# Kernel tuning notes

Hardware: AMD Instinct MI355X
Metric: run time of the kernel (lower is better)

## Reference

```python
"""One inference step of a bidirectional hybrid diffusion / flow-matching trunk (DEPTH layers), run for
(i) a context pass over new requests and (ii) a denoising step over noisy latent tokens, with shared weights.

Layer l (sandwich RMSNorm, adaLN shift/scale/gate from SiLU(cond) @ w_mod[l]):
  even l: one combined input projection -> [bidirectional chunked GLA heads | windowed GQA heads with sink]
          -> concatenated -> one output projection
  odd  l: multi-head latent attention (low-rank q / kv, decoupled 2-D rotary key)
  every l: squared-ReLU MLP (hidden 4*D_MODEL)
Context tokens are modulated by c_ctx and read only context tokens; latent tokens read all context tokens
(and, for GLA, start each direction's scan from that direction's final context state).

Inputs:
  x_prompt       (BATCH, SEQ, D_MODEL)
  x_sample       (DEC_BATCH, DEC_SEQ, D_MODEL)
  state_gla_fwd  (DEC_BATCH, N_AB, H_A, DK_A, DV_A)   final forward context scan state per even layer
  state_gla_bwd  (DEC_BATCH, N_AB, H_A, DK_A, DV_A)   final backward context scan state per even layer
  cache_swa_k    (DEC_BATCH, N_AB, PAST_LEN, KV_B, D_B) context keys of windowed GQA (no rotary)
  cache_swa_v    (DEC_BATCH, N_AB, PAST_LEN, KV_B, D_B) context values of windowed GQA
  cache_mla_ckv  (DEC_BATCH, N_C, PAST_LEN, KV_LORA)  normalised compressed context kv latent per odd layer
  cache_mla_kr   (DEC_BATCH, N_C, PAST_LEN, ROPE_C)   decoupled context key (no rotary) per odd layer
  c              (DEC_BATCH, D_MODEL), c_ctx (D_MODEL,), then weights.
Output tuple:
  (y_prompt (BATCH, SEQ, D_MODEL), y_sample (DEC_BATCH, DEC_SEQ, D_MODEL),
   new_state_gla_fwd (BATCH, N_AB, H_A, DK_A, DV_A), new_state_gla_bwd (BATCH, N_AB, H_A, DK_A, DV_A),
   new_cache_swa_k (BATCH, N_AB, SEQ, KV_B, D_B), new_cache_swa_v (BATCH, N_AB, SEQ, KV_B, D_B),
   new_cache_mla_ckv (BATCH, N_C, SEQ, KV_LORA), new_cache_mla_kr (BATCH, N_C, SEQ, ROPE_C))
"""
import jax
import jax.numpy as jnp
from jax import lax

D_MODEL = 1024
BATCH = 16
SEQ = 256
DEPTH = 4
DEC_BATCH = 2
DEC_SEQ = 1024
PAST_LEN = 512

GRID_W = 64
N_AB = (DEPTH + 1) // 2
N_C = DEPTH // 2
D_FF = 4 * D_MODEL
EPS = 1e-6
ROPE_BASE = 10000.0
Q_BLOCK = 128
H_A = 4
DK_A = D_MODEL // 16
DV_A = D_MODEL // 8
GK_RANK = 16
GATE_NORM = 16.0
GLA_CHUNK = 64
H_B = 8
KV_B = 2
G_B = H_B // KV_B
D_B = 64
WINDOW = 128
WIN_BLOCK = 128
AB_SPLITS = (H_A * DK_A, H_A * DK_A, H_A * DV_A, H_A * DV_A, 2 * GK_RANK, H_B * D_B, KV_B * D_B, KV_B * D_B)
AB_IN = 2 * H_A * DK_A + 2 * H_A * DV_A + 2 * GK_RANK + H_B * D_B + 2 * KV_B * D_B
MIX_AB = H_A * DV_A + H_B * D_B
H_C = 16
NOPE_C = 64
ROPE_C = 32
V_C = 64
Q_LORA = 384
KV_LORA = 256
DOWN_C = Q_LORA + KV_LORA + ROPE_C


def rmsnorm(x, g):
    xf = x.astype(jnp.float32)
    y = xf * lax.rsqrt(jnp.mean(xf * xf, axis=-1, keepdims=True) + EPS)
    return (y * g.astype(jnp.float32)).astype(x.dtype)


def split_last(x, sizes):
    out, o = [], 0
    for s in sizes:
        out.append(x[..., o:o + s])
        o += s
    return out


def rope_2d(x, rows, cols):
    hd = x.shape[-1]
    nf = hd // 4
    inv = ROPE_BASE ** (-jnp.arange(nf, dtype=jnp.float32) / nf)
    ang = jnp.stack([rows[:, None] * inv, cols[:, None] * inv], axis=1)
    ang = ang.reshape((ang.shape[0],) + (1,) * (x.ndim - 3) + (2, nf))
    cos, sin = jnp.cos(ang), jnp.sin(ang)
    xr = x.astype(jnp.float32).reshape(x.shape[:-1] + (2, 2, nf))
    x1, x2 = xr[..., 0, :], xr[..., 1, :]
    out = jnp.stack([x1 * cos - x2 * sin, x1 * sin + x2 * cos], axis=-2)
    return out.reshape(x.shape).astype(x.dtype)


def adaln(cvec, w_mod, b_mod):
    m = jax.nn.silu(cvec) @ w_mod + b_mod
    m = m.reshape(cvec.shape[0], 1, 6, D_MODEL)
    return [m[:, :, i] for i in range(6)]


def pre(x, g, shift, scale):
    return rmsnorm(x, g) * (1 + scale) + shift


def post(x, out, g, gate):
    return x + gate * rmsnorm(out, g)


def sq_relu_mlp(h, w1, w2):
    return jnp.square(jax.nn.relu(h @ w1)) @ w2


def gla_chunked(q, k, v, g, s0):
    B, L, H, _ = q.shape
    dv = v.shape[-1]
    nc = L // GLA_CHUNK

    def chunks(a):
        return a.astype(jnp.float32).reshape(B, nc, GLA_CHUNK, H, a.shape[-1]).transpose(1, 0, 3, 2, 4)

    causal = jnp.tril(jnp.ones((GLA_CHUNK, GLA_CHUNK), dtype=bool))

    def step(s, inp):
        qc, kc, vc, gc = inp
        b = jnp.cumsum(gc, axis=2)
        o_inter = jnp.einsum('bhtd,bhde->bhte', qc * jnp.exp(b), s)
        diff = b[:, :, :, None, :] - b[:, :, None, :, :]
        decay = jnp.exp(jnp.where(causal[:, :, None], diff, -jnp.inf))
        att = jnp.einsum('bhtsd,bhsd->bhts', qc[:, :, :, None, :] * decay, kc)
        o_intra = jnp.einsum('bhts,bhse->bhte', att, vc)
        b_last = b[:, :, -1:, :]
        s_new = jnp.exp(b_last[:, :, 0, :])[..., None] * s + jnp.einsum('bhsd,bhse->bhde', kc * jnp.exp(b_last - b), vc)
        return s_new, o_inter + o_intra

    s_fin, o = lax.scan(step, s0.astype(jnp.float32), (chunks(q), chunks(k), chunks(v), chunks(g)))
    o = o.transpose(1, 0, 3, 2, 4).reshape(B, L, H, dv)
    return o, s_fin


def dense_attn(q, k, v, scale, sink=None):
    B, Lq, KV, G, d = q.shape
    nb = Lq // Q_BLOCK
    qb = q.reshape(B, nb, Q_BLOCK, KV, G, d).transpose(1, 0, 2, 3, 4, 5)

    def block(qblk):
        s = jnp.einsum('bqkgd,bskd->bkgqs', qblk, k).astype(jnp.float32) * scale
        if sink is not None:
            sk = jnp.broadcast_to(sink.astype(jnp.float32).reshape(1, KV, G, 1, 1), s.shape[:-1] + (1,))
            p = jax.nn.softmax(jnp.concatenate([sk, s], axis=-1), axis=-1)[..., 1:]
        else:
            p = jax.nn.softmax(s, axis=-1)
        return jnp.einsum('bkgqs,bskd->bqkgd', p.astype(v.dtype), v)

    o = lax.map(block, qb)
    return o.transpose(1, 0, 2, 3, 4, 5).reshape(B, Lq, KV, G, v.shape[-1])


def banded_attn(q, k, v, k_ctx, v_ctx, scale, sink):
    B, L, KV, G, d = q.shape
    W = WIN_BLOCK
    nb = L // W
    Lc = k_ctx.shape[1]
    qb = q.reshape(B, nb, W, KV, G, d)

    def band(a):
        ap = jnp.pad(a, ((0, 0), (W, W), (0, 0), (0, 0))).reshape(B, nb + 2, W, KV, a.shape[-1])
        return jnp.concatenate([ap[:, :-2], ap[:, 1:-1], ap[:, 2:]], axis=2)

    kb, vb = band(k), band(v)
    qi = jnp.arange(L).reshape(nb, W)
    ki = jnp.arange(nb)[:, None] * W - W + jnp.arange(3 * W)[None, :]
    mask = (ki[:, None, :] >= 0) & (ki[:, None, :] < L) & (jnp.abs(qi[:, :, None] - ki[:, None, :]) <= WINDOW)
    s_loc = jnp.einsum('bnqkgd,bnskd->bnkgqs', qb, kb).astype(jnp.float32) * scale
    s_loc = jnp.where(mask[None, :, None, None], s_loc, -jnp.inf)
    s_ctx = jnp.einsum('bnqkgd,bckd->bnkgqc', qb, k_ctx).astype(jnp.float32) * scale
    s_sink = jnp.broadcast_to(sink.astype(jnp.float32).reshape(1, 1, KV, G, 1, 1), s_ctx.shape[:-1] + (1,))
    p = jax.nn.softmax(jnp.concatenate([s_sink, s_ctx, s_loc], axis=-1), axis=-1)
    p_ctx = p[..., 1:1 + Lc].astype(v.dtype)
    p_loc = p[..., 1 + Lc:].astype(v.dtype)
    o = jnp.einsum('bnkgqc,bckd->bnqkgd', p_ctx, v_ctx) + jnp.einsum('bnkgqs,bnskd->bnqkgd', p_loc, vb)
    return o.reshape(B, L, KV, G, v.shape[-1])


def mixer_ab(h, w_in, w_gk_f, b_gk_f, w_gk_b, b_gk_b, g_gla, sink, w_out, ctx=None, pos=None):
    B, L, _ = h.shape
    q_a, k_a, v_a, g_a, gk_lo, q_b, k_b, v_b = split_last(h @ w_in, AB_SPLITS)
    q_a = q_a.reshape(B, L, H_A, DK_A) * (DK_A ** -0.5)
    k_a = k_a.reshape(B, L, H_A, DK_A)
    v_a = v_a.reshape(B, L, H_A, DV_A)

    def log_decay(lo, w, b):
        return (jax.nn.log_sigmoid((lo @ w + b).astype(jnp.float32)) / GATE_NORM).reshape(B, L, H_A, DK_A)

    ld_f = log_decay(gk_lo[..., :GK_RANK], w_gk_f, b_gk_f)
    ld_b = log_decay(gk_lo[..., GK_RANK:], w_gk_b, b_gk_b)
    if ctx is None:
        s0_f = jnp.zeros((B, H_A, DK_A, DV_A), jnp.float32)
        s0_b = jnp.zeros((B, H_A, DK_A, DV_A), jnp.float32)
    else:
        s0_f, s0_b, k_ctx, v_ctx = ctx
    rev = lambda a: jnp.flip(a, axis=1)
    o_fwd, s_fwd = gla_chunked(q_a, k_a, v_a, ld_f, s0_f)
    o_bwd, s_bwd = gla_chunked(rev(q_a), rev(k_a), rev(v_a), rev(ld_b), s0_b)
    o_gla = (o_fwd + rev(o_bwd)).astype(h.dtype)
    o_gla = rmsnorm(o_gla, g_gla) * jax.nn.silu(g_a.reshape(B, L, H_A, DV_A))

    q_b = q_b.reshape(B, L, H_B, D_B)
    k_b = k_b.reshape(B, L, KV_B, D_B)
    v_b = v_b.reshape(B, L, KV_B, D_B)
    scale = D_B ** -0.5
    sink_g = sink.reshape(KV_B, G_B)
    if ctx is None:
        o_swa = dense_attn(q_b.reshape(B, L, KV_B, G_B, D_B), k_b, v_b, scale, sink_g)
        new = (s_fwd.astype(h.dtype), s_bwd.astype(h.dtype), k_b, v_b)
    else:
        rows, cols = pos
        q_b = rope_2d(q_b, rows, cols)
        k_b = rope_2d(k_b, rows, cols)
        o_swa = banded_attn(q_b.reshape(B, L, KV_B, G_B, D_B), k_b, v_b, k_ctx, v_ctx, scale, sink_g)
        new = None
    out = jnp.concatenate([o_gla.reshape(B, L, H_A * DV_A), o_swa.reshape(B, L, H_B * D_B)], axis=-1) @ w_out
    return out, new


def mla_expand(c_kv, k_rope, w_ukv):
    B, L, _ = c_kv.shape
    kv = (c_kv @ w_ukv).reshape(B, L, H_C, NOPE_C + V_C)
    k = jnp.concatenate([kv[..., :NOPE_C], jnp.broadcast_to(k_rope[:, :, None, :], (B, L, H_C, ROPE_C))], axis=-1)
    return k, kv[..., NOPE_C:]


def mixer_c(h, w_down, g_q, g_kv, w_uq, w_ukv, w_o, ctx=None, pos=None):
    B, L, _ = h.shape
    c_q, c_kv, k_rope = split_last(h @ w_down, (Q_LORA, KV_LORA, ROPE_C))
    q = (rmsnorm(c_q, g_q) @ w_uq).reshape(B, L, H_C, NOPE_C + ROPE_C)
    c_kv = rmsnorm(c_kv, g_kv)
    if ctx is None:
        k, v = mla_expand(c_kv, k_rope, w_ukv)
        new = (c_kv, k_rope)
    else:
        rows, cols = pos
        q = jnp.concatenate([q[..., :NOPE_C], rope_2d(q[..., NOPE_C:], rows, cols)], axis=-1)
        k, v = mla_expand(c_kv, rope_2d(k_rope, rows, cols), w_ukv)
        ckv_ctx, kr_ctx = ctx
        k_c, v_c = mla_expand(ckv_ctx, kr_ctx, w_ukv)
        k = jnp.concatenate([k_c, k], axis=1)
        v = jnp.concatenate([v_c, v], axis=1)
        new = None
    o = dense_attn(q[:, :, :, None, :], k, v, (NOPE_C + ROPE_C) ** -0.5)
    return o.reshape(B, L, H_C * V_C) @ w_o, new


def setup_inputs(seed: int = 0) -> dict:
    key = jax.random.key(seed)
    ks = jax.random.split(key, 32)

    def nrm(k, shape, scale):
        return jax.random.normal(k, shape, jnp.float32) * scale

    return {
        'x_prompt': nrm(ks[0], (BATCH, SEQ, D_MODEL), 1.0),
        'x_sample': nrm(ks[1], (DEC_BATCH, DEC_SEQ, D_MODEL), 1.0),
        'state_gla_fwd': nrm(ks[2], (DEC_BATCH, N_AB, H_A, DK_A, DV_A), 0.5),
        'state_gla_bwd': nrm(ks[3], (DEC_BATCH, N_AB, H_A, DK_A, DV_A), 0.5),
        'cache_swa_k': nrm(ks[4], (DEC_BATCH, N_AB, PAST_LEN, KV_B, D_B), 1.0),
        'cache_swa_v': nrm(ks[5], (DEC_BATCH, N_AB, PAST_LEN, KV_B, D_B), 1.0),
        'cache_mla_ckv': nrm(ks[6], (DEC_BATCH, N_C, PAST_LEN, KV_LORA), 1.0),
        'cache_mla_kr': nrm(ks[7], (DEC_BATCH, N_C, PAST_LEN, ROPE_C), 1.0),
        'c': nrm(ks[8], (DEC_BATCH, D_MODEL), 1.0),
        'c_ctx': nrm(ks[9], (D_MODEL,), 1.0),
        'w_mod': nrm(ks[10], (DEPTH, D_MODEL, 6 * D_MODEL), 0.5 * D_MODEL ** -0.5),
        'b_mod': nrm(ks[11], (DEPTH, 6 * D_MODEL), 0.02),
        'g_norm': 1.0 + nrm(ks[12], (DEPTH, 4, D_MODEL), 0.05),
        'w_ff1': nrm(ks[13], (DEPTH, D_MODEL, D_FF), D_MODEL ** -0.5),
        'w_ff2': nrm(ks[14], (DEPTH, D_FF, D_MODEL), D_FF ** -0.5),
        'w_in_ab': nrm(ks[15], (N_AB, D_MODEL, AB_IN), D_MODEL ** -0.5),
        'w_gk_f': nrm(ks[16], (N_AB, GK_RANK, H_A * DK_A), GK_RANK ** -0.5),
        'b_gk_f': nrm(ks[17], (N_AB, H_A * DK_A), 0.1),
        'w_gk_b': nrm(ks[18], (N_AB, GK_RANK, H_A * DK_A), GK_RANK ** -0.5),
        'b_gk_b': nrm(ks[19], (N_AB, H_A * DK_A), 0.1),
        'g_gla': 1.0 + nrm(ks[20], (N_AB, DV_A), 0.05),
        'swa_sink': nrm(ks[21], (N_AB, H_B), 0.5),
        'w_out_ab': nrm(ks[22], (N_AB, MIX_AB, D_MODEL), MIX_AB ** -0.5),
        'w_mla_down': nrm(ks[23], (N_C, D_MODEL, DOWN_C), D_MODEL ** -0.5),
        'g_mla_q': 1.0 + nrm(ks[24], (N_C, Q_LORA), 0.05),
        'g_mla_kv': 1.0 + nrm(ks[25], (N_C, KV_LORA), 0.05),
        'w_mla_uq': nrm(ks[26], (N_C, Q_LORA, H_C * (NOPE_C + ROPE_C)), Q_LORA ** -0.5),
        'w_mla_ukv': nrm(ks[27], (N_C, KV_LORA, H_C * (NOPE_C + V_C)), KV_LORA ** -0.5),
        'w_mla_o': nrm(ks[28], (N_C, H_C * V_C, D_MODEL), (H_C * V_C) ** -0.5),
    }


def reference(x_prompt, x_sample, state_gla_fwd, state_gla_bwd, cache_swa_k, cache_swa_v, cache_mla_ckv,
              cache_mla_kr, c, c_ctx, w_mod, b_mod, g_norm, w_ff1, w_ff2, w_in_ab, w_gk_f, b_gk_f, w_gk_b,
              b_gk_b, g_gla, swa_sink, w_out_ab, w_mla_down, g_mla_q, g_mla_kv, w_mla_uq, w_mla_ukv, w_mla_o):
    n_rows = x_sample.shape[1] // GRID_W
    rows = jnp.repeat(jnp.arange(n_rows, dtype=jnp.float32), GRID_W)
    cols = jnp.tile(jnp.arange(GRID_W, dtype=jnp.float32), n_rows)
    pos = (rows, cols)

    xp, xs = x_prompt, x_sample
    st_f, st_b, sk, sv, ckv, ckr = [], [], [], [], [], []
    for l in range(DEPTH):
        mp = adaln(c_ctx[None, :], w_mod[l], b_mod[l])
        ms = adaln(c, w_mod[l], b_mod[l])
        g = g_norm[l]
        hp = pre(xp, g[0], mp[0], mp[1])
        hs = pre(xs, g[0], ms[0], ms[1])
        i = l // 2
        if l % 2 == 0:
            wts = (w_in_ab[i], w_gk_f[i], b_gk_f[i], w_gk_b[i], b_gk_b[i], g_gla[i], swa_sink[i], w_out_ab[i])
            op, (s_f, s_b, k_c, v_c) = mixer_ab(hp, *wts)
            os_, _ = mixer_ab(hs, *wts, ctx=(state_gla_fwd[:, i], state_gla_bwd[:, i], cache_swa_k[:, i], cache_swa_v[:, i]), pos=pos)
            st_f.append(s_f)
            st_b.append(s_b)
            sk.append(k_c)
            sv.append(v_c)
        else:
            wts = (w_mla_down[i], g_mla_q[i], g_mla_kv[i], w_mla_uq[i], w_mla_ukv[i], w_mla_o[i])
            op, (c_kv, k_r) = mixer_c(hp, *wts)
            os_, _ = mixer_c(hs, *wts, ctx=(cache_mla_ckv[:, i], cache_mla_kr[:, i]), pos=pos)
            ckv.append(c_kv)
            ckr.append(k_r)
        xp = post(xp, op, g[1], mp[2])
        xs = post(xs, os_, g[1], ms[2])
        xp = post(xp, sq_relu_mlp(pre(xp, g[2], mp[3], mp[4]), w_ff1[l], w_ff2[l]), g[3], mp[5])
        xs = post(xs, sq_relu_mlp(pre(xs, g[2], ms[3], ms[4]), w_ff1[l], w_ff2[l]), g[3], ms[5])

    new_state_gla_fwd = jnp.stack(st_f, axis=1)
    new_state_gla_bwd = jnp.stack(st_b, axis=1)
    new_cache_swa_k = jnp.stack(sk, axis=1)
    new_cache_swa_v = jnp.stack(sv, axis=1)
    new_cache_mla_ckv = jnp.stack(ckv, axis=1)
    new_cache_mla_kr = jnp.stack(ckr, axis=1)
    return (xp, xs, new_state_gla_fwd, new_state_gla_bwd, new_cache_swa_k, new_cache_swa_v, new_cache_mla_ckv, new_cache_mla_kr)
```

## Files before the change

### kernel.hip

```cpp
#include <hip/hip_runtime.h>
#include <hip/hip_cooperative_groups.h>
#include <cstdio>
#include <cstdint>
namespace cg = cooperative_groups;

#ifndef MK_ONE_LAUNCH
#define MK_ONE_LAUNCH 1
#endif

#define LAS __attribute__((address_space(3)))
#define GAS __attribute__((address_space(1)))
typedef unsigned short bf16_t;
typedef short bf16x8 __attribute__((ext_vector_type(8)));
typedef float f32x4 __attribute__((ext_vector_type(4)));
typedef float f32x2 __attribute__((ext_vector_type(2)));
typedef unsigned u32x4 __attribute__((ext_vector_type(4)));
typedef unsigned u32x2 __attribute__((ext_vector_type(2)));

constexpr int D = 1024, TP = 4096, TS = 2048, T = TP + TS, FF = 4096;
constexpr int NPROJ = 2336, NPROJ_PAD = 2560, NDOWN = 672, NDOWN_PAD = 768;
constexpr int C_QA = 0, C_KA = 256, C_VA = 512, C_GA = 1024, C_LO = 1536, C_QB = 1568, C_KB = 2080, C_VB = 2208;
constexpr float EPS = 1e-6f;
constexpr int NTHREADS = 512, NWAVES = 8;
constexpr int LDS_BYTES = 147456;

constexpr size_t O_X = 0, O_SF = 6291456, O_SB = 7340032, O_CK = 8388608, O_CV = 9437184, O_CKV = 10485760, O_CKR = 12582912;

constexpr size_t MiB = 1u << 20;
constexpr size_t WS_WFF1 = 0, WS_WFF2 = 32 * MiB, WS_WIN = 64 * MiB, WS_WOUT = 74 * MiB, WS_WDOWN = 78 * MiB, WS_WUQ = 81 * MiB,
                 WS_WUKV = 84 * MiB, WS_WO = 86 * MiB, WS_MOD = 90 * MiB, WS_TAB = 91 * MiB, WS_CSK = 92 * MiB, WS_CSV = 93 * MiB,
                 WS_H = 94 * MiB, WS_MIX = 106 * MiB, WS_OUT = 118 * MiB, WS_U = 166 * MiB, WS_PROJ = 214 * MiB, WS_CTL = 250 * MiB;
constexpr size_t CTL_BYTES = 16384;
constexpr size_t WS_LOC = WS_U, WS_DEC = WS_U + 24 * MiB;
constexpr size_t WS_Q = WS_U, WS_KVX = WS_U + 18 * MiB;
constexpr size_t WS_DOWN = WS_PROJ, WS_CQ = WS_PROJ + 18 * MiB, WS_CKV = WS_PROJ + 23 * MiB, WS_KR = WS_PROJ + 27 * MiB;
constexpr size_t OUT_SPLIT = (size_t)T * D;
constexpr size_t DOWN_SPLIT = (WS_DOWN - WS_OUT) / 4;

__device__ __forceinline__ unsigned f2bf(float f) { unsigned u = __builtin_bit_cast(unsigned, f); return (u + 0x7fffu + ((u >> 16) & 1u)) >> 16; }
__device__ __forceinline__ unsigned pk2(float lo, float hi) { return f2bf(lo) | (f2bf(hi) << 16); }
__device__ __forceinline__ float bf2f(unsigned short b) { return __builtin_bit_cast(float, (unsigned)b << 16); }
__device__ __forceinline__ float bflo(unsigned w) { return __builtin_bit_cast(float, w << 16); }
__device__ __forceinline__ float bfhi(unsigned w) { return __builtin_bit_cast(float, w & 0xffff0000u); }
__device__ __forceinline__ void unpack8(const u32x4 v, float* f) {
    f[0] = bflo(v.x); f[1] = bfhi(v.x); f[2] = bflo(v.y); f[3] = bfhi(v.y); f[4] = bflo(v.z); f[5] = bfhi(v.z); f[6] = bflo(v.w); f[7] = bfhi(v.w);
}
__device__ __forceinline__ u32x4 pack8(const float* f) { u32x4 o; o.x = pk2(f[0], f[1]); o.y = pk2(f[2], f[3]); o.z = pk2(f[4], f[5]); o.w = pk2(f[6], f[7]); return o; }
__device__ __forceinline__ float wave_sum(float v) {
#pragma unroll
    for (int o = 1; o < 64; o <<= 1) v += __shfl_xor(v, o);
    return v;
}
__device__ __forceinline__ float xor16_max(float x) { const unsigned u = __builtin_bit_cast(unsigned, x); auto r = __builtin_amdgcn_permlane16_swap(u, u, false, false); return fmaxf(__builtin_bit_cast(float, (unsigned)r[0]), __builtin_bit_cast(float, (unsigned)r[1])); }
__device__ __forceinline__ float xor32_max(float x) { const unsigned u = __builtin_bit_cast(unsigned, x); auto r = __builtin_amdgcn_permlane32_swap(u, u, false, false); return fmaxf(__builtin_bit_cast(float, (unsigned)r[0]), __builtin_bit_cast(float, (unsigned)r[1])); }
__device__ __forceinline__ float xor16_add(float x) { const unsigned u = __builtin_bit_cast(unsigned, x); auto r = __builtin_amdgcn_permlane16_swap(u, u, false, false); return __builtin_bit_cast(float, (unsigned)r[0]) + __builtin_bit_cast(float, (unsigned)r[1]); }
__device__ __forceinline__ float xor32_add(float x) { const unsigned u = __builtin_bit_cast(unsigned, x); auto r = __builtin_amdgcn_permlane32_swap(u, u, false, false); return __builtin_bit_cast(float, (unsigned)r[0]) + __builtin_bit_cast(float, (unsigned)r[1]); }
__device__ __forceinline__ unsigned cvtpk(float lo, float hi) { unsigned r; asm volatile("v_cvt_pk_bf16_f32 %0, %1, %2" : "=v"(r) : "v"(lo), "v"(hi)); return r; }
__device__ __forceinline__ float silu_f(float x) { return x / (1.f + __expf(-x)); }

namespace pg8 {
constexpr int BM = 256, BK = 64, HALF = 128, HTB = HALF * BK * 2, NXCD = 8, WGM = 8;
__host__ __device__ __forceinline__ int lds_byte(int r, int c) { const int st = (r >> 4) * 2 + (c >> 5), rr = r & 15, cc = c & 31, ob = rr * 64 + cc * 2; return st * 1024 + (ob ^ (((ob >> 9) & 1) << 5)); }
__host__ __device__ __forceinline__ void stage_rc(int b, int& R, int& C) { const int st = b / 1024, sb = b % 1024, swz = sb ^ (((sb >> 9) & 1) << 5); R = (st >> 1) * 16 + swz / 64; C = (st & 1) * 32 + (swz % 64) / 2; }
__host__ __device__ __forceinline__ int perm32(int rho) { const int n = rho >> 4, i = rho & 15; return 8 * (i >> 2) + 4 * n + (i & 3); }

struct Unit { int pm, pn; };
struct Gemm { const bf16_t* A; const bf16_t* Bt; int M, N, K, lda, ldb, npn, a_split; };

struct StaticOrder {
    int nM, nN, nwg, G, c;
    __device__ void init(int M, int N, int G_, int c_) { nM = M / BM; nN = N / BM; nwg = nM * nN; G = G_; c = c_; }
    __device__ bool next(int i, Unit& u) const {
        const long L = (long)i * G + c; if (L >= nwg) return false;
        int wgid = (int)L; { const int q = nwg / NXCD, r = nwg % NXCD, xcd = wgid % NXCD, off = wgid / NXCD; wgid = (xcd < r ? xcd * (q + 1) : r * (q + 1) + (xcd - r) * q) + off; }
        const int nig = WGM * nN, gid = wgid / nig, fm = gid * WGM, gsz = (nM - fm) < WGM ? (nM - fm) : WGM;
        u.pm = fm + ((wgid % nig) % gsz); u.pn = (wgid % nig) / gsz; return true;
    }
};

__device__ __forceinline__ unsigned cvt_pk_bf16(float lo, float hi) { unsigned r; asm volatile("v_cvt_pk_bf16_f32 %0, %1, %2" : "=v"(r) : "v"(lo), "v"(hi)); return r; }

template <int ACT  > struct EpiBf16 {
    static constexpr bool PERM = true;
    bf16_t* O; int ldc;
    __device__ __forceinline__ void operator()(const f32x4 (&acc)[2][2][4][2], const Unit& u, int wr, int wc, int fr, int fq) const {
        const int row0 = u.pm * BM + wr * 64 + fr, col0 = u.pn * BM + wc * 32 + 8 * fq;
#pragma unroll
        for (int ai = 0; ai < 2; ++ai)
#pragma unroll
            for (int m = 0; m < 4; ++m) { __builtin_amdgcn_sched_barrier(0); bf16_t* rowp = O + (size_t)(row0 + ai * HALF + m * 16) * ldc + col0;
#pragma unroll
                for (int bj = 0; bj < 2; ++bj) { f32x4 v0 = acc[ai][bj][m][0], v1 = acc[ai][bj][m][1];
                    if (ACT == 1) {
#pragma unroll
                        for (int j = 0; j < 4; ++j) { float a = fmaxf(v0[j], 0.f), b = fmaxf(v1[j], 0.f); v0[j] = a * a; v1[j] = b * b; } }
                    u32x4 w; w.x = cvt_pk_bf16(v0[0], v0[1]); w.y = cvt_pk_bf16(v0[2], v0[3]); w.z = cvt_pk_bf16(v1[0], v1[1]); w.w = cvt_pk_bf16(v1[2], v1[3]);
                    *(u32x4*)(rowp + bj * HALF) = w; } }
    }
};
struct EpiProj {
    static constexpr bool PERM = true;
    bf16_t* O; float* outp; int li;
    __device__ __forceinline__ void operator()(const f32x4 (&acc)[2][2][4][2], const Unit& u, int wr, int wc, int fr, int fq) const {
        const int row0 = u.pm * BM + wr * 64 + fr, col0 = u.pn * BM + wc * 32 + 8 * fq;
#pragma unroll
        for (int ai = 0; ai < 2; ++ai)
#pragma unroll
            for (int m = 0; m < 4; ++m) { __builtin_amdgcn_sched_barrier(0); const int row = row0 + ai * HALF + m * 16; bf16_t* rowp = O + (size_t)row * NPROJ_PAD + col0;
#pragma unroll
                for (int bj = 0; bj < 2; ++bj) { const f32x4 v0 = acc[ai][bj][m][0], v1 = acc[ai][bj][m][1];
                    u32x4 w; w.x = cvt_pk_bf16(v0[0], v0[1]); w.y = cvt_pk_bf16(v0[2], v0[3]); w.z = cvt_pk_bf16(v1[0], v1[1]); w.w = cvt_pk_bf16(v1[2], v1[3]);
                    *(u32x4*)(rowp + bj * HALF) = w;
                    const int col = col0 + bj * HALF;
                    if (row < TP && col >= C_KB && col < NPROJ) {
                        const int b = row >> 8, t = row & 255;
                        float* dst = outp + ((col < C_VB) ? (O_CK - C_KB) : (O_CV - C_VB)) + ((size_t)((b * 2 + li) * 256 + t)) * 128 + col;
                        *(f32x4*)dst = v0; *(f32x4*)(dst + 4) = v1; } } }
    }
};
struct EpiSplitBf16 {
    static constexpr bool PERM = true;
    bf16_t* O; int ldc; int npn; size_t split_stride;
    __device__ __forceinline__ void operator()(const f32x4 (&acc)[2][2][4][2], const Unit& u, int wr, int wc, int fr, int fq) const {
        const int s = u.pn / npn, pn = u.pn - s * npn;
        bf16_t* base = O + (size_t)s * split_stride;
        const int row0 = u.pm * BM + wr * 64 + fr, col0 = pn * BM + wc * 32 + 8 * fq;
#pragma unroll
        for (int ai = 0; ai < 2; ++ai)
#pragma unroll
            for (int m = 0; m < 4; ++m) { __builtin_amdgcn_sched_barrier(0); bf16_t* rowp = base + (size_t)(row0 + ai * HALF + m * 16) * ldc + col0;
#pragma unroll
                for (int bj = 0; bj < 2; ++bj) { const f32x4 v0 = acc[ai][bj][m][0], v1 = acc[ai][bj][m][1];
                    u32x4 w; w.x = cvt_pk_bf16(v0[0], v0[1]); w.y = cvt_pk_bf16(v0[2], v0[3]); w.z = cvt_pk_bf16(v1[0], v1[1]); w.w = cvt_pk_bf16(v1[2], v1[3]);
                    *(u32x4*)(rowp + bj * HALF) = w; } }
    }
};
struct EpiF32 {
    static constexpr bool PERM = true;
    float* O; int ldc; int npn; size_t split_stride;
    __device__ __forceinline__ void operator()(const f32x4 (&acc)[2][2][4][2], const Unit& u, int wr, int wc, int fr, int fq) const {
        const int s = u.pn / npn, pn = u.pn - s * npn;
        float* base = O + (size_t)s * split_stride;
        const int row0 = u.pm * BM + wr * 64 + fr, col0 = pn * BM + wc * 32 + 8 * fq;
#pragma unroll
        for (int ai = 0; ai < 2; ++ai)
#pragma unroll
            for (int m = 0; m < 4; ++m) { __builtin_amdgcn_sched_barrier(0); float* rowp = base + (size_t)(row0 + ai * HALF + m * 16) * ldc + col0;
#pragma unroll
                for (int bj = 0; bj < 2; ++bj) { *(f32x4*)(rowp + bj * HALF) = acc[ai][bj][m][0]; *(f32x4*)(rowp + bj * HALF + 4) = acc[ai][bj][m][1]; } }
    }
};

template <class Epi, class Sched>
__device__ __forceinline__ void gemm_phase(LAS unsigned char* lds, const Gemm g, const Sched& S, const Epi& E, const int tid) {
    const int wid = __builtin_amdgcn_readfirstlane(tid >> 6), lane = tid & 63, wr = wid >> 2, wc = wid & 3, fr = lane & 15, fq = lane >> 4;
    const int K = g.K, nt = K / BK;
    unsigned voffA[2], voffB[2];
#pragma unroll
    for (int i = 0; i < 2; ++i) { int R, C; stage_rc(tid * 16 + i * 8192, R, C); const int Rb = Epi::PERM ? ((R & ~31) + perm32(R & 31)) : R;
        voffA[i] = (unsigned)(R * g.lda + C) * 2u; voffB[i] = (unsigned)(Rb * g.ldb + C) * 2u; }
    const size_t kstep = (size_t)(BK * 2);
    const size_t hstepA = (size_t)HALF * g.lda * 2, hstepB = (size_t)HALF * g.ldb * 2;
    const size_t tstepA = 2 * hstepA, tstepB = 2 * hstepB;
    const unsigned ldsw = (unsigned)wid * 1024u;
    const int aoff = lds_byte(wr * 64 + fr, fq * 8), boff = lds_byte(wc * 32 + fr, fq * 8);
#define PG8_SA(b, h) (((b) * 2 + (h)) * HTB)
#define PG8_SB(b, h) ((4 + (b) * 2 + (h)) * HTB)
#define PG8_STAGE(bufoff, gbase, voff) do { _Pragma("unroll") for (int _i = 0; _i < 2; ++_i) \
        __builtin_amdgcn_global_load_lds((const unsigned*)((const char*)(gbase) + (voff)[_i]), (LAS unsigned*)(lds + (bufoff) + ldsw + _i * 8192), 16, 0, 0); } while (0)
#define PG8_LDA(dst, b, h) do { _Pragma("unroll") for (int m = 0; m < 4; ++m) _Pragma("unroll") for (int k = 0; k < 2; ++k) dst[m][k] = *(const LAS bf16x8*)(lds + PG8_SA(b, h) + aoff + m * 2048 + k * 1024); } while (0)
#define PG8_LDB(dst, b, h) do { _Pragma("unroll") for (int n = 0; n < 2; ++n) _Pragma("unroll") for (int k = 0; k < 2; ++k) dst[n][k] = *(const LAS bf16x8*)(lds + PG8_SB(b, h) + boff + n * 2048 + k * 1024); } while (0)
#define PG8_MMA(ai, bj, At, Bt) do { __builtin_amdgcn_s_setprio(1); _Pragma("unroll") for (int m = 0; m < 4; ++m) _Pragma("unroll") for (int n = 0; n < 2; ++n) _Pragma("unroll") for (int k = 0; k < 2; ++k) \
        acc[ai][bj][m][n] = __builtin_amdgcn_mfma_f32_16x16x32_bf16(Bt[n][k], At[m][k], acc[ai][bj][m][n], 0, 0, 0); __builtin_amdgcn_s_setprio(0); } while (0)
#define PG8_WAIT_V(n) asm volatile("s_waitcnt vmcnt(" #n ")" ::: "memory")
#define PG8_WAIT_L(n) asm volatile("s_waitcnt lgkmcnt(" #n ")" ::: "memory")
#define PG8_BAR __builtin_amdgcn_s_barrier()
#define PG8_SCHED __builtin_amdgcn_sched_barrier(0)
#define PG8_UA(u) ((const char*)g.A + (size_t)(u).pm * tstepA + (size_t)((u).pn / g.npn) * (size_t)g.a_split * 2)
#define PG8_UB(u) ((const char*)g.Bt + (size_t)(u).pn * tstepB)
    Unit cur, nxt; int ui = 0;
    if (!S.next(0, cur)) return;
    f32x4 acc[2][2][4][2];
#pragma unroll
    for (int a = 0; a < 2; ++a)
#pragma unroll
        for (int b = 0; b < 2; ++b)
#pragma unroll
            for (int m = 0; m < 4; ++m)
#pragma unroll
                for (int n = 0; n < 2; ++n) acc[a][b][m][n] = (f32x4){0.f, 0.f, 0.f, 0.f};
    bf16x8 At[4][2], B0[2][2], B1[2][2];
    const char* cA = PG8_UA(cur); const char* cB = PG8_UB(cur);
    PG8_STAGE(PG8_SB(0, 0), cB, voffB); PG8_STAGE(PG8_SB(0, 1), cB + hstepB, voffB); PG8_STAGE(PG8_SA(0, 0), cA, voffA); PG8_STAGE(PG8_SA(0, 1), cA + hstepA, voffA);
    if (wr == 1) PG8_BAR;
    PG8_WAIT_V(2); PG8_BAR;
    PG8_STAGE(PG8_SB(1, 0), cB + kstep, voffB); PG8_STAGE(PG8_SA(1, 0), cA + kstep, voffA); PG8_STAGE(PG8_SB(1, 1), cB + hstepB + kstep, voffB);
    PG8_WAIT_V(6); PG8_BAR;
    for (;;) {
        const bool has_next = S.next(ui + 1, nxt);
        const char* nA = has_next ? PG8_UA(nxt) : cA; const char* nB = has_next ? PG8_UB(nxt) : cB;
        for (int t = 0; t < nt; t += 2) {
            const bool last = (t == nt - 2);
            const char* a1 = cA + (size_t)(t + 1) * kstep;
            const char* a2 = last ? nA : cA + (size_t)(t + 2) * kstep; const char* b2 = last ? nB : cB + (size_t)(t + 2) * kstep;
            const char* a3 = a2 + kstep; const char* b3 = b2 + kstep;
            PG8_LDB(B0, 0, 0); PG8_LDB(B1, 0, 1); PG8_SCHED; PG8_LDA(At, 0, 0); PG8_STAGE(PG8_SA(1, 1), a1 + hstepA, voffA);
            PG8_WAIT_V(8); PG8_WAIT_L(0); PG8_BAR; PG8_MMA(0, 0, At, B0); PG8_MMA(0, 1, At, B1); PG8_BAR; PG8_SCHED;
            PG8_LDA(At, 0, 1); PG8_STAGE(PG8_SB(0, 0), b2, voffB); PG8_STAGE(PG8_SB(0, 1), b2 + hstepB, voffB); PG8_STAGE(PG8_SA(0, 0), a2, voffA);
            PG8_WAIT_V(8); PG8_WAIT_L(0); PG8_BAR; PG8_MMA(1, 0, At, B0); PG8_MMA(1, 1, At, B1); PG8_BAR; PG8_SCHED;
            PG8_LDB(B0, 1, 0); PG8_LDB(B1, 1, 1); PG8_SCHED; PG8_LDA(At, 1, 0); PG8_STAGE(PG8_SA(0, 1), a2 + hstepA, voffA);
            PG8_WAIT_V(8); PG8_WAIT_L(0); PG8_BAR; PG8_MMA(0, 0, At, B0); PG8_MMA(0, 1, At, B1); PG8_BAR; PG8_SCHED;
            PG8_LDA(At, 1, 1); PG8_STAGE(PG8_SB(1, 0), b3, voffB); PG8_STAGE(PG8_SB(1, 1), b3 + hstepB, voffB); PG8_STAGE(PG8_SA(1, 0), a3, voffA);
            PG8_WAIT_V(8); PG8_WAIT_L(0); PG8_BAR; PG8_MMA(1, 0, At, B0); PG8_MMA(1, 1, At, B1); PG8_BAR; PG8_SCHED;
        }
        if (wr == 0) PG8_BAR;
        E(acc, cur, wr, wc, fr, fq);
        if (!has_next) break;
#pragma unroll
        for (int a = 0; a < 2; ++a)
#pragma unroll
            for (int b = 0; b < 2; ++b)
#pragma unroll
                for (int m = 0; m < 4; ++m)
#pragma unroll
                    for (int n = 0; n < 2; ++n) acc[a][b][m][n] = (f32x4){0.f, 0.f, 0.f, 0.f};
        cur = nxt; cA = nA; cB = nB; ++ui;
        if (wr == 1) PG8_BAR;
    }
    PG8_WAIT_V(0);
    PG8_BAR;
#undef PG8_SA
#undef PG8_SB
#undef PG8_STAGE
#undef PG8_LDA
#undef PG8_LDB
#undef PG8_MMA
#undef PG8_WAIT_V
#undef PG8_WAIT_L
#undef PG8_BAR
#undef PG8_SCHED
#undef PG8_UA
#undef PG8_UB
}
}

struct Args { const float* in[29]; float* out; unsigned char* ws; int ph_lo, ph_hi; };
struct Ctx { unsigned char* ws; float* out; int z, tid, bid, G; };

#define MFMA16(a, b, c) __builtin_amdgcn_mfma_f32_16x16x32_bf16((a), (b), (c), 0, 0, 0)

__device__ __forceinline__ void transpose_item(const float* W, int K, int N, bf16_t* WT, int npad, int ksub, LAS float* scr, int item, int lane) {
    const int nblk = N / 32, kb = item / nblk, nb = item % nblk, k0 = 64 * kb, n0 = 32 * nb;
#pragma unroll 8
    for (int i = 0; i < 32; ++i) { const int kk = 2 * i + (lane >> 5); scr[kk * 33 + (lane & 31)] = W[(size_t)(k0 + kk) * N + n0 + (lane & 31)]; }
    asm volatile("s_waitcnt lgkmcnt(0)" ::: "memory");
    const int c = lane & 7;
    const int ks = k0 / ksub, kin = k0 - ks * ksub;
    bf16_t* dbase = WT + (size_t)ks * npad * ksub + kin + 8 * c;
#pragma unroll
    for (int j = 0; j < 4; ++j) { const int n = (lane >> 3) + 8 * j; const LAS float* s = scr + (8 * c) * 33 + n;
        u32x4 o; o.x = pk2(s[0 * 33], s[1 * 33]); o.y = pk2(s[2 * 33], s[3 * 33]); o.z = pk2(s[4 * 33], s[5 * 33]); o.w = pk2(s[6 * 33], s[7 * 33]);
        *(u32x4*)(dbase + (size_t)(n0 + n) * ksub) = o; }
    asm volatile("s_waitcnt lgkmcnt(0)" ::: "memory");
}

struct MatDesc { const float* W; bf16_t* WT; int K, N, npad, ksub, items; };
__device__ __forceinline__ MatDesc get_mat(const Args& a, const Ctx& cx, int mi) {
    MatDesc m; unsigned char* ws = cx.ws;
    if (mi < 4)       { m.W = (a.in[13] + cx.z) + (size_t)mi * D * FF; m.WT = (bf16_t*)(ws + WS_WFF1) + (size_t)mi * FF * D; m.K = D; m.N = FF; m.npad = FF; m.ksub = D; }
    else if (mi < 8)  { const int l = mi - 4; m.W = (a.in[14] + cx.z) + (size_t)l * FF * D; m.WT = (bf16_t*)(ws + WS_WFF2) + (size_t)l * FF * D; m.K = FF; m.N = D; m.npad = D; m.ksub = FF / 2; }
    else if (mi < 10) { const int i = mi - 8; m.W = (a.in[15] + cx.z) + (size_t)i * D * NPROJ; m.WT = (bf16_t*)(ws + WS_WIN) + (size_t)i * NPROJ_PAD * D; m.K = D; m.N = NPROJ; m.npad = NPROJ_PAD; m.ksub = D; }
    else if (mi < 12) { const int i = mi - 10; m.W = (a.in[22] + cx.z) + (size_t)i * D * D; m.WT = (bf16_t*)(ws + WS_WOUT) + (size_t)i * D * D; m.K = D; m.N = D; m.npad = D; m.ksub = D / 2; }
    else if (mi < 14) { const int i = mi - 12; m.W = (a.in[23] + cx.z) + (size_t)i * D * NDOWN; m.WT = (bf16_t*)(ws + WS_WDOWN) + (size_t)i * NDOWN_PAD * D; m.K = D; m.N = NDOWN; m.npad = NDOWN_PAD; m.ksub = D / 2; }
    else if (mi < 16) { const int i = mi - 14; m.W = (a.in[26] + cx.z) + (size_t)i * 384 * 1536; m.WT = (bf16_t*)(ws + WS_WUQ) + (size_t)i * 1536 * 384; m.K = 384; m.N = 1536; m.npad = 1536; m.ksub = 384; }
    else if (mi < 18) { const int i = mi - 16; m.W = (a.in[27] + cx.z) + (size_t)i * 256 * 2048; m.WT = (bf16_t*)(ws + WS_WUKV) + (size_t)i * 2048 * 256; m.K = 256; m.N = 2048; m.npad = 2048; m.ksub = 256; }
    else              { const int i = mi - 18; m.W = (a.in[28] + cx.z) + (size_t)i * D * D; m.WT = (bf16_t*)(ws + WS_WO) + (size_t)i * D * D; m.K = D; m.N = D; m.npad = D; m.ksub = D / 2; }
    m.items = (m.K / 64) * (m.N / 32);
    return m;
}

__device__ __forceinline__ void prologue(const Args& a, const Ctx& cx, LAS unsigned char* lds) {
    const int tid = cx.tid, lane = tid & 63, wave = tid >> 6, G = cx.G, bid = cx.bid;
    unsigned char* ws = cx.ws;
    {
        LAS float* sc = (LAS float*)lds;
        LAS float* red = (LAS float*)(lds + 12288);
        for (int i = tid; i < 3 * D; i += NTHREADS) { const int g = i >> 10, k = i & 1023; const float v = (g == 0) ? (a.in[9] + cx.z)[k] : (a.in[8] + cx.z)[(g - 1) * D + k]; sc[i] = silu_f(v); }
        __syncthreads();
        float* MOD = (float*)(ws + WS_MOD);
        for (int it = bid; it < 4 * 48; it += G) {
            const int l = it / 48, jb = it % 48, jq = tid & 31, kg = tid >> 5, j = jb * 128 + jq * 4;
            const float* wp = (a.in[10] + cx.z) + ((size_t)l * D + kg * 64) * 6144 + j;
            f32x4 a0 = {0.f, 0.f, 0.f, 0.f}, a1 = a0, a2 = a0;
#pragma unroll 8
            for (int k = 0; k < 64; ++k) { const f32x4 w = *(const f32x4*)(wp + (size_t)k * 6144); const int kk = kg * 64 + k;
                a0 += w * sc[kk]; a1 += w * sc[D + kk]; a2 += w * sc[2 * D + kk]; }
#pragma unroll
            for (int e = 0; e < 4; ++e) { red[(kg * 3 + 0) * 128 + jq * 4 + e] = a0[e]; red[(kg * 3 + 1) * 128 + jq * 4 + e] = a1[e]; red[(kg * 3 + 2) * 128 + jq * 4 + e] = a2[e]; }
            __syncthreads();
            if (tid < 384) { const int g = tid >> 7, jj = tid & 127; float s = 0.f;
#pragma unroll
                for (int q = 0; q < 16; ++q) s += red[(q * 3 + g) * 128 + jj];
                MOD[((size_t)l * 3 + g) * 6144 + jb * 128 + jj] = s + (a.in[11] + cx.z)[(size_t)l * 6144 + jb * 128 + jj]; }
            __syncthreads();
        }
    }
    __syncthreads();
    {
        LAS float* scr = (LAS float*)(lds + wave * 16384);
        const int gw = bid * NWAVES + wave, NGW = G * NWAVES;
        int base = 0;
        for (int mi = 0; mi < 20; ++mi) {
            const MatDesc m = get_mat(a, cx, mi);
            int first = (gw - base) % NGW; if (first < 0) first += NGW;
            for (int it = first; it < m.items; it += NGW) transpose_item(m.W, m.K, m.N, m.WT, m.npad, m.ksub, scr, it, lane);
            base += m.items;
        }
    }
    {
        const size_t gt = (size_t)bid * NTHREADS + tid, NGT = (size_t)G * NTHREADS;
        for (int i = 0; i < 2; ++i) {
            u32x4* z1 = (u32x4*)((bf16_t*)(ws + WS_WIN) + (size_t)i * NPROJ_PAD * D + (size_t)NPROJ * D);
            for (size_t x = gt; x < (size_t)(NPROJ_PAD - NPROJ) * D / 8; x += NGT) z1[x] = (u32x4){0u, 0u, 0u, 0u};
            for (int ks = 0; ks < 2; ++ks) {
                u32x4* z2 = (u32x4*)((bf16_t*)(ws + WS_WDOWN) + (size_t)i * NDOWN_PAD * D + (size_t)ks * NDOWN_PAD * (D / 2) + (size_t)NDOWN * (D / 2));
                for (size_t x = gt; x < (size_t)(NDOWN_PAD - NDOWN) * (D / 2) / 8; x += NGT) z2[x] = (u32x4){0u, 0u, 0u, 0u}; }
        }
        f32x2* tab64 = (f32x2*)(ws + WS_TAB); f32x2* tab32 = tab64 + 64 * 16;
        for (size_t x = gt; x < 64 * 16; x += NGT) { const int pos = (int)x >> 4, f = (int)x & 15; const float inv = powf(10000.f, -(float)f / 16.f); const float ang = (float)pos * inv; tab64[x] = (f32x2){cosf(ang), sinf(ang)}; }
        for (size_t x = gt; x < 64 * 8; x += NGT) { const int pos = (int)x >> 3, f = (int)x & 7; const float inv = powf(10000.f, -(float)f / 8.f); const float ang = (float)pos * inv; tab32[x] = (f32x2){cosf(ang), sinf(ang)}; }
        bf16_t* csk = (bf16_t*)(ws + WS_CSK); bf16_t* csv = (bf16_t*)(ws + WS_CSV);
        for (size_t x = gt; x < (size_t)2 * 2 * 512 * 128 / 4; x += NGT) {
            const size_t e = x * 4; const int b = (int)(e / (2 * 65536)), i = (int)(e / 65536) & 1; const size_t r = e % 65536;
            const size_t d = ((size_t)(i * 2 + b)) * 65536 + r;
            const f32x4 k = *(const f32x4*)((a.in[4] + cx.z) + e), v = *(const f32x4*)((a.in[5] + cx.z) + e);
            *(u32x2*)(csk + d) = (u32x2){pk2(k[0], k[1]), pk2(k[2], k[3])};
            *(u32x2*)(csv + d) = (u32x2){pk2(v[0], v[1]), pk2(v[2], v[3])};
        }
    }
}

__device__ __forceinline__ int mod_group(int r) { return r < TP ? 0 : 1 + ((r - TP) >> 10); }

__device__ __forceinline__ void pre_rows(const Args& a, const Ctx& cx, int l) {
    const int lane = cx.tid & 63, gw = cx.bid * NWAVES + (cx.tid >> 6), NGW = cx.G * NWAVES;
    const float* MOD = (const float*)(cx.ws + WS_MOD) + (size_t)l * 3 * 6144;
    const float* gA = (a.in[12] + cx.z) + (size_t)l * 4 * D;
    bf16_t* H = (bf16_t*)(cx.ws + WS_H);
    for (int r = gw; r < T; r += NGW) {
        const float* xr = (r < TP) ? (a.in[0] + cx.z) + (size_t)r * D : (a.in[1] + cx.z) + (size_t)(r - TP) * D;
        const float* m = MOD + (size_t)mod_group(r) * 6144;
        f32x4 v[4]; float s = 0.f;
#pragma unroll
        for (int j = 0; j < 4; ++j) { v[j] = *(const f32x4*)(xr + lane * 4 + 256 * j); s += v[j][0] * v[j][0] + v[j][1] * v[j][1] + v[j][2] * v[j][2] + v[j][3] * v[j][3]; }
        f32x4 vg[4], vsh[4], vsc[4];
#pragma unroll
        for (int j = 0; j < 4; ++j) { const int c = lane * 4 + 256 * j; vg[j] = *(const f32x4*)(gA + c); vsh[j] = *(const f32x4*)(m + c); vsc[j] = *(const f32x4*)(m + D + c); }
        const float rstd = rsqrtf(wave_sum(s) * (1.f / D) + EPS);
#pragma unroll
        for (int j = 0; j < 4; ++j) { const int c = lane * 4 + 256 * j;
            const f32x4 g = vg[j], sh = vsh[j], scl = vsc[j];
            const f32x4 h = v[j] * rstd * g * (scl + 1.f) + sh;
            *(u32x2*)(H + (size_t)r * D + c) = (u32x2){pk2(h[0], h[1]), pk2(h[2], h[3])}; }
    }
}

__device__ __forceinline__ void post_rows(const Args& a, const Ctx& cx, bool x_from_input, const float* gate_base  , const float* gB,
                                          bool has_next, const float* gC, const float* shift_base, const float* scale_base, bool dry) {
    constexpr int RB = 3;
    const int lane = cx.tid & 63, gw = cx.bid * NWAVES + (cx.tid >> 6), NGW = cx.G * NWAVES;
    const bf16_t* OUT = (const bf16_t*)(cx.ws + WS_OUT);
    bf16_t* H = dry ? (bf16_t*)(cx.ws + WS_U + 24 * MiB) : (bf16_t*)(cx.ws + WS_H);
    float* xout = dry ? (float*)(cx.ws + WS_U) : cx.out;
    for (int rb = gw * RB; rb < T; rb += NGW * RB) {
        f32x4 o[RB][4], x[RB][4]; float s[RB], s2[RB]; size_t mg[RB];
        const size_t mg0 = (size_t)mod_group(rb < T ? rb : T - 1) * 6144;
        f32x4 vgB[4], vgt[4];
#pragma unroll
        for (int j = 0; j < 4; ++j) { const int c = lane * 4 + 256 * j; vgB[j] = *(const f32x4*)(gB + c); vgt[j] = *(const f32x4*)(gate_base + mg0 + c); }
#pragma unroll
        for (int q = 0; q < RB; ++q) { const int r = (rb + q < T) ? rb + q : T - 1;
            const float* xr = x_from_input ? ((r < TP) ? (a.in[0] + cx.z) + (size_t)r * D : (a.in[1] + cx.z) + (size_t)(r - TP) * D) : cx.out + (size_t)r * D;
            mg[q] = (size_t)mod_group(r) * 6144;
#pragma unroll
            for (int j = 0; j < 4; ++j) { const int c = lane * 4 + 256 * j;
                { const u32x2 p0 = *(const u32x2*)(OUT + (size_t)r * D + c), p1 = *(const u32x2*)(OUT + OUT_SPLIT + (size_t)r * D + c);
                  o[q][j] = (f32x4){bflo(p0.x) + bflo(p1.x), bfhi(p0.x) + bfhi(p1.x), bflo(p0.y) + bflo(p1.y), bfhi(p0.y) + bfhi(p1.y)}; }
                x[q][j] = *(const f32x4*)(xr + c); } }
#pragma unroll
        for (int q = 0; q < RB; ++q) { float t = 0.f;
#pragma unroll
            for (int j = 0; j < 4; ++j) t += o[q][j][0] * o[q][j][0] + o[q][j][1] * o[q][j][1] + o[q][j][2] * o[q][j][2] + o[q][j][3] * o[q][j][3];
            s[q] = t; }
#pragma unroll
        for (int off = 1; off < 64; off <<= 1) {
#pragma unroll
            for (int q = 0; q < RB; ++q) s[q] += __shfl_xor(s[q], off); }
#pragma unroll
        for (int q = 0; q < RB; ++q) { const int r = rb + q; const float rstd = rsqrtf(s[q] * (1.f / D) + EPS); float t = 0.f;
            const bool same = (mg[q] == mg0);
#pragma unroll
            for (int j = 0; j < 4; ++j) { const int c = lane * 4 + 256 * j;
                const f32x4 gt = same ? vgt[j] : *(const f32x4*)(gate_base + mg[q] + c);
                x[q][j] = x[q][j] + gt * (o[q][j] * rstd * vgB[j]);
                if (r < T) *(f32x4*)(xout + (size_t)r * D + c) = x[q][j];
                t += x[q][j][0] * x[q][j][0] + x[q][j][1] * x[q][j][1] + x[q][j][2] * x[q][j][2] + x[q][j][3] * x[q][j][3]; }
            s2[q] = t; }
        if (has_next) {
            f32x4 vgC[4], vsh[4], vsc[4];
#pragma unroll
            for (int j = 0; j < 4; ++j) { const int c = lane * 4 + 256 * j; vgC[j] = *(const f32x4*)(gC + c); vsh[j] = *(const f32x4*)(shift_base + mg0 + c); vsc[j] = *(const f32x4*)(scale_base + mg0 + c); }
#pragma unroll
            for (int off = 1; off < 64; off <<= 1) {
#pragma unroll
                for (int q = 0; q < RB; ++q) s2[q] += __shfl_xor(s2[q], off); }
#pragma unroll
            for (int q = 0; q < RB; ++q) { const int r = rb + q; const float rstd2 = rsqrtf(s2[q] * (1.f / D) + EPS);
                const bool same = (mg[q] == mg0);
#pragma unroll
                for (int j = 0; j < 4; ++j) { const int c = lane * 4 + 256 * j;
                    const f32x4 sh = same ? vsh[j] : *(const f32x4*)(shift_base + mg[q] + c), scl = same ? vsc[j] : *(const f32x4*)(scale_base + mg[q] + c);
                    const f32x4 h = x[q][j] * rstd2 * vgC[j] * (scl + 1.f) + sh;
                    if (r < T) *(u32x2*)(H + (size_t)r * D + c) = (u32x2){pk2(h[0], h[1]), pk2(h[2], h[3])}; } }
        }
    }
}

__device__ __forceinline__ void mla_mid(const Args& a, const Ctx& cx, int i) {
    constexpr int RB = 3;
    const int lane = cx.tid & 63, gw = cx.bid * NWAVES + (cx.tid >> 6), NGW = cx.G * NWAVES;
    const float* DOWN = (const float*)(cx.ws + WS_OUT);
    bf16_t* CQ = (bf16_t*)(cx.ws + WS_CQ); bf16_t* CKV = (bf16_t*)(cx.ws + WS_CKV); bf16_t* KR = (bf16_t*)(cx.ws + WS_KR);
    const float* gq = (a.in[24] + cx.z) + (size_t)i * 384; const float* gkv = (a.in[25] + cx.z) + (size_t)i * 256;
    const f32x2* tab32 = (const f32x2*)(cx.ws + WS_TAB) + 64 * 16;
    for (int r = T + gw; r < T + 1024; r += NGW) {
        const int rr = r - T, b = rr >> 9, j = rr & 511;
        const float* src = (a.in[6] + cx.z) + ((size_t)((b * 2 + i) * 512 + j)) * 256;
        float v[4];
#pragma unroll
        for (int q = 0; q < 4; ++q) v[q] = src[lane + 64 * q];
        const float kr = (lane < 32) ? (a.in[7] + cx.z)[((size_t)((b * 2 + i) * 512 + j)) * 32 + lane] : 0.f;
#pragma unroll
        for (int q = 0; q < 4; ++q) CKV[(size_t)r * 256 + lane + 64 * q] = (bf16_t)f2bf(v[q]);
        if (lane < 32) KR[(size_t)r * 32 + lane] = (bf16_t)f2bf(kr);
    }
    for (int rb = gw * RB; rb < T; rb += NGW * RB) {
        float q[RB][6], kv[RB][4], kr[RB], ot[RB], sq[RB], sk[RB], vq[6], vk[4];
#pragma unroll
        for (int j = 0; j < 6; ++j) vq[j] = gq[lane + 64 * j];
#pragma unroll
        for (int j = 0; j < 4; ++j) vk[j] = gkv[lane + 64 * j];
#pragma unroll
        for (int u = 0; u < RB; ++u) { const int r = (rb + u < T) ? rb + u : T - 1; const float* dr = DOWN + (size_t)r * NDOWN_PAD;
#pragma unroll
            for (int j = 0; j < 6; ++j) q[u][j] = dr[lane + 64 * j] + dr[DOWN_SPLIT + lane + 64 * j];
#pragma unroll
            for (int j = 0; j < 4; ++j) kv[u][j] = dr[384 + lane + 64 * j] + dr[DOWN_SPLIT + 384 + lane + 64 * j];
            kr[u] = dr[640 + (lane & 31)] + dr[DOWN_SPLIT + 640 + (lane & 31)];
            ot[u] = dr[640 + ((lane & 31) ^ 8)] + dr[DOWN_SPLIT + 640 + ((lane & 31) ^ 8)]; }
#pragma unroll
        for (int u = 0; u < RB; ++u) { float s = 0.f, t = 0.f;
#pragma unroll
            for (int j = 0; j < 6; ++j) s += q[u][j] * q[u][j];
#pragma unroll
            for (int j = 0; j < 4; ++j) t += kv[u][j] * kv[u][j];
            sq[u] = s; sk[u] = t; }
#pragma unroll
        for (int off = 1; off < 64; off <<= 1) {
#pragma unroll
            for (int u = 0; u < RB; ++u) { sq[u] += __shfl_xor(sq[u], off); sk[u] += __shfl_xor(sk[u], off); } }
#pragma unroll
        for (int u = 0; u < RB; ++u) { const int r = rb + u; if (r >= T) continue;
            const float rq = rsqrtf(sq[u] * (1.f / 384.f) + EPS), rk = rsqrtf(sk[u] * (1.f / 256.f) + EPS);
#pragma unroll
            for (int j = 0; j < 6; ++j) CQ[(size_t)r * 384 + lane + 64 * j] = (bf16_t)f2bf(q[u][j] * rq * vq[j]);
#pragma unroll
            for (int j = 0; j < 4; ++j) { const float v = kv[u][j] * rk * vk[j]; CKV[(size_t)r * 256 + lane + 64 * j] = (bf16_t)f2bf(v);
                if (r < TP) { const int b = r >> 8, t = r & 255; cx.out[O_CKV + ((size_t)((b * 2 + i) * 256 + t)) * 256 + lane + 64 * j] = v; } }
            if (lane < 32) {
                if (r < TP) { const int b = r >> 8, t = r & 255; cx.out[O_CKR + ((size_t)((b * 2 + i) * 256 + t)) * 32 + lane] = kr[u]; KR[(size_t)r * 32 + lane] = (bf16_t)f2bf(kr[u]); }
                else {
                    const int t = (r - TP) & 1023, half = lane >> 4, p = (lane >> 3) & 1, f = lane & 7, pos = half ? (t & 63) : (t >> 6);
                    const f32x2 cs = tab32[pos * 8 + f];
                    const float v = p ? (ot[u] * cs[1] + kr[u] * cs[0]) : (kr[u] * cs[0] - ot[u] * cs[1]);
                    KR[(size_t)r * 32 + lane] = (bf16_t)f2bf(v);
                }
            }
        }
    }
}

struct KSeg { const bf16_t* K; int kstride; const bf16_t* K2; int k2stride; const bf16_t* V; int vstride; int k_lo, k_hi; int rope; int mask; };
struct AttnArgs { const bf16_t* Q; int qstride; int qpos0; int qrope  ; int nseg; KSeg seg0, seg1;
                  float m0, l0, scale; bf16_t* O; int ostride; const f32x2* tab64; const f32x2* tab32; };

__device__ __forceinline__ u32x4 rope8(const u32x4 own, const u32x4 partner, int p, const f32x2* tab) {
    float a[8], b[8], o[8]; unpack8(own, a); unpack8(partner, b);
#pragma unroll
    for (int e = 0; e < 8; ++e) { const f32x2 cs = tab[e]; o[e] = p ? (b[e] * cs[1] + a[e] * cs[0]) : (a[e] * cs[0] - b[e] * cs[1]); }
    return pack8(o);
}

template <int DQK>
__device__ __forceinline__ void attn_unit(LAS unsigned char* lds, const AttnArgs& A, const int tid) {
    constexpr int KT = 64;
    constexpr int QS = DQK + 8, VS = KT + 8, NCH = DQK / 8, NKS = DQK / 32, KCH = KT * NCH, KPT = (KCH + NTHREADS - 1) / NTHREADS, VPT = KT / 64, NT = KT / 16;
    LAS bf16_t* Qs = (LAS bf16_t*)lds;
    LAS bf16_t* Ks = Qs + 128 * QS;
    LAS bf16_t* VT = Ks + 2 * KT * QS;
    const int lane = tid & 63, w = tid >> 6, fr = lane & 15, fq = lane >> 4;
    const int n0 = (A.seg0.k_hi - A.seg0.k_lo) / KT, n1 = (A.nseg > 1) ? ((A.seg1.k_hi - A.seg1.k_lo) / KT) : 0, ntiles = n0 + n1;
    int kkey[KPT], kch[KPT];
#pragma unroll
    for (int i = 0; i < KPT; ++i) { const int c = tid + i * NTHREADS; kkey[i] = c / NCH; kch[i] = c % NCH; }
    const int vkey = tid & 63, vch = tid >> 6;
    u32x4 kr[KPT], kp[KPT], vr[VPT]; int pf_kt = 0, pf_rope = 0, pf_mask = 0;
#define ATT_PREFETCH(j) do { const bool s0_ = (j) < n0; const KSeg S = s0_ ? A.seg0 : A.seg1; const int kt = s0_ ? (A.seg0.k_lo + KT * (j)) : (A.seg1.k_lo + KT * ((j) - n0)); \
        _Pragma("unroll") for (int i = 0; i < KPT; ++i) if (tid + i * NTHREADS < KCH) { const int d0 = kch[i] * 8; \
            if (DQK == 96 && kch[i] >= 8) kr[i] = *(const u32x4*)(S.K2 + (size_t)(kt + kkey[i]) * S.k2stride + (d0 - 64)); \
            else { const bf16_t* src = S.K + (size_t)(kt + kkey[i]) * S.kstride; kr[i] = *(const u32x4*)(src + d0); if (DQK == 64 && S.rope) kp[i] = *(const u32x4*)(src + (d0 ^ 16)); } } \
        _Pragma("unroll") for (int i = 0; i < VPT; ++i) vr[i] = *(const u32x4*)(S.V + (size_t)(kt + vkey + 64 * i) * S.vstride + vch * 8); \
        pf_kt = kt; pf_rope = S.rope; pf_mask = S.mask; } while (0)
#define ATT_WRITE(buf) do { LAS bf16_t* Kb = Ks + (buf) * KT * QS; LAS bf16_t* Vb = VT + (buf) * 64 * VS; \
        _Pragma("unroll") for (int i = 0; i < KPT; ++i) if (tid + i * NTHREADS < KCH) { u32x4 v = kr[i]; \
            if (DQK == 64 && pf_rope) { const int t = pf_kt + kkey[i], ch = kch[i], half = ch >> 2, p = (ch >> 1) & 1, f0 = (ch & 1) * 8, pos = half ? (t & 63) : (t >> 6); v = rope8(v, kp[i], p, A.tab64 + pos * 16 + f0); } \
            *(LAS u32x4*)(Kb + kkey[i] * QS + kch[i] * 8) = v; } \
        _Pragma("unroll") for (int i = 0; i < VPT; ++i) { LAS bf16_t* dst = Vb + (vch * 8) * VS + vkey + 64 * i; const u32x4 v = vr[i]; \
          dst[0 * VS] = (bf16_t)(v.x & 0xffff); dst[1 * VS] = (bf16_t)(v.x >> 16); dst[2 * VS] = (bf16_t)(v.y & 0xffff); dst[3 * VS] = (bf16_t)(v.y >> 16); \
          dst[4 * VS] = (bf16_t)(v.z & 0xffff); dst[5 * VS] = (bf16_t)(v.z >> 16); dst[6 * VS] = (bf16_t)(v.w & 0xffff); dst[7 * VS] = (bf16_t)(v.w >> 16); } } while (0)
    ATT_PREFETCH(0);
    __syncthreads();
    for (int c = tid; c < 128 * NCH; c += NTHREADS) {
        const int qi = c / NCH, ch = c % NCH, d0 = ch * 8;
        const bf16_t* src = A.Q + (size_t)qi * A.qstride;
        u32x4 v = *(const u32x4*)(src + d0);
        const int t = A.qpos0 + qi;
        if (A.qrope == 1) { const int half = ch >> 2, p = (ch >> 1) & 1, f0 = (ch & 1) * 8, pos = half ? (t & 63) : (t >> 6);
            const u32x4 pv = *(const u32x4*)(src + (d0 ^ 16)); v = rope8(v, pv, p, A.tab64 + pos * 16 + f0); }
        else if (A.qrope == 2 && ch >= 8) { const int c2 = ch - 8, half = c2 >> 1, p = c2 & 1, pos = half ? (t & 63) : (t >> 6);
            const u32x4 pv = *(const u32x4*)(src + 64 + ((c2 ^ 1) * 8)); v = rope8(v, pv, p, A.tab32 + pos * 8); }
        *(LAS u32x4*)(Qs + qi * QS + d0) = v;
    }
    ATT_WRITE(0);
    int cur_kt = pf_kt, cur_mask = pf_mask;
    if (ntiles > 1) ATT_PREFETCH(1);
    __syncthreads();
    bf16x8 Qf[NKS];
#pragma unroll
    for (int ks = 0; ks < NKS; ++ks) Qf[ks] = *(const LAS bf16x8*)(Qs + (w * 16 + fr) * QS + ks * 32 + fq * 8);
    const float scl2 = A.scale * 1.4426950408889634f;
    float m = (A.m0 > -1e29f) ? A.m0 * 1.4426950408889634f : A.m0, l = (fq == 0) ? A.l0 : 0.f;
    f32x4 Oa[4];
#pragma unroll
    for (int dt = 0; dt < 4; ++dt) Oa[dt] = (f32x4){0.f, 0.f, 0.f, 0.f};
    const int qp = A.qpos0 + w * 16 + fr;
    for (int j = 0; j < ntiles; ++j) {
        const LAS bf16_t* Kb = Ks + (j & 1) * KT * QS; const LAS bf16_t* Vb = VT + (j & 1) * 64 * VS;
        f32x4 st[NT];
#pragma unroll
        for (int nt = 0; nt < NT; ++nt) { st[nt] = (f32x4){0.f, 0.f, 0.f, 0.f};
#pragma unroll
            for (int ks = 0; ks < NKS; ++ks) { const bf16x8 kf = *(const LAS bf16x8*)(Kb + (nt * 16 + fr) * QS + ks * 32 + fq * 8); st[nt] = MFMA16(kf, Qf[ks], st[nt]); } }
        float mx = -1e30f;
#pragma unroll
        for (int nt = 0; nt < NT; ++nt)
#pragma unroll
            for (int jj = 0; jj < 4; ++jj) { float sc = st[nt][jj] * scl2;
                if (cur_mask) { const int kpos = cur_kt + nt * 16 + fq * 4 + jj; const int dd = qp - kpos; if (dd > 128 || dd < -128) sc = -1e30f; }
                st[nt][jj] = sc; mx = fmaxf(mx, sc); }
        mx = xor16_max(mx); mx = xor32_max(mx);
        const float mn = fmaxf(m, mx), alpha = __builtin_amdgcn_exp2f(m - mn);
        float rs = 0.f;
#pragma unroll
        for (int nt = 0; nt < NT; ++nt)
#pragma unroll
            for (int jj = 0; jj < 4; ++jj) { const float pe = __builtin_amdgcn_exp2f(st[nt][jj] - mn); st[nt][jj] = pe; rs += pe; }
        l = l * alpha + rs; m = mn;
#pragma unroll
        for (int dt = 0; dt < 4; ++dt) Oa[dt] = Oa[dt] * alpha;
#pragma unroll
        for (int kk = 0; kk < KT / 32; ++kk) {
            u32x4 pb; pb.x = cvtpk(st[2 * kk][0], st[2 * kk][1]); pb.y = cvtpk(st[2 * kk][2], st[2 * kk][3]); pb.z = cvtpk(st[2 * kk + 1][0], st[2 * kk + 1][1]); pb.w = cvtpk(st[2 * kk + 1][2], st[2 * kk + 1][3]);
            const bf16x8 pf = __builtin_bit_cast(bf16x8, pb);
#pragma unroll
            for (int dt = 0; dt < 4; ++dt) {
                const LAS bf16_t* vp = Vb + (dt * 16 + fr) * VS + 32 * kk + fq * 4;
                const u32x2 v0 = *(const LAS u32x2*)vp, v1 = *(const LAS u32x2*)(vp + 16);
                const u32x4 vv = {v0.x, v0.y, v1.x, v1.y};
                Oa[dt] = MFMA16(__builtin_bit_cast(bf16x8, vv), pf, Oa[dt]);
            }
        }
        if (j + 1 < ntiles) { ATT_WRITE((j + 1) & 1); cur_kt = pf_kt; cur_mask = pf_mask; if (j + 2 < ntiles) ATT_PREFETCH(j + 2); }
        __syncthreads();
    }
#undef ATT_PREFETCH
#undef ATT_WRITE
    l = xor16_add(l); l = xor32_add(l);
    const float inv = 1.f / l;
    bf16_t* op = A.O + (size_t)(w * 16 + fr) * A.ostride + fq * 4;
#pragma unroll
    for (int dt = 0; dt < 4; ++dt) *(u32x2*)(op + dt * 16) = (u32x2){pk2(Oa[dt][0] * inv, Oa[dt][1] * inv), pk2(Oa[dt][2] * inv, Oa[dt][3] * inv)};
}

__device__ __forceinline__ void swa_unit(const Args& a, const Ctx& cx, LAS unsigned char* lds, int i, int u) {
    const bf16_t* PROJ = (const bf16_t*)(cx.ws + WS_PROJ); bf16_t* MIX = (bf16_t*)(cx.ws + WS_MIX);
    AttnArgs A;
    A.tab64 = (const f32x2*)(cx.ws + WS_TAB); A.tab32 = A.tab64 + 64 * 16;
    A.qstride = NPROJ_PAD; A.ostride = D; A.scale = 0.125f; A.l0 = 1.f;
    if (u < 128) {
        const int b = u >> 6, hq = (u >> 3) & 7, qt = u & 7, kv = hq >> 2, row0 = TP + b * 1024, q0 = qt * 128;
        A.Q = PROJ + (size_t)(row0 + q0) * NPROJ_PAD + C_QB + hq * 64; A.qpos0 = q0; A.qrope = 1; A.nseg = 2;
        A.m0 = (a.in[21] + cx.z)[i * 8 + hq];
        const bf16_t* csk = (const bf16_t*)(cx.ws + WS_CSK) + ((size_t)(i * 2 + b)) * 65536 + kv * 64;
        const bf16_t* csv = (const bf16_t*)(cx.ws + WS_CSV) + ((size_t)(i * 2 + b)) * 65536 + kv * 64;
        A.seg0 = KSeg{csk, 128, nullptr, 0, csv, 128, 0, 512, 0, 0};
        const int lo = q0 - 128 < 0 ? 0 : q0 - 128, hi = q0 + 256 > 1024 ? 1024 : q0 + 256;
        A.seg1 = KSeg{PROJ + (size_t)row0 * NPROJ_PAD + C_KB + kv * 64, NPROJ_PAD, nullptr, 0, PROJ + (size_t)row0 * NPROJ_PAD + C_VB + kv * 64, NPROJ_PAD, lo, hi, 1, 1};
        A.O = MIX + (size_t)(row0 + q0) * D + 512 + hq * 64;
    } else {
        const int v = u - 128, b = v >> 4, hq = (v >> 1) & 7, qt = v & 1, kv = hq >> 2, row0 = b * 256, q0 = qt * 128;
        A.Q = PROJ + (size_t)(row0 + q0) * NPROJ_PAD + C_QB + hq * 64; A.qpos0 = q0; A.qrope = 0; A.nseg = 1;
        A.m0 = (a.in[21] + cx.z)[i * 8 + hq];
        A.seg0 = KSeg{PROJ + (size_t)row0 * NPROJ_PAD + C_KB + kv * 64, NPROJ_PAD, nullptr, 0, PROJ + (size_t)row0 * NPROJ_PAD + C_VB + kv * 64, NPROJ_PAD, 0, 256, 0, 0};
        A.seg1 = A.seg0;
        A.O = MIX + (size_t)(row0 + q0) * D + 512 + hq * 64;
    }
    attn_unit<64>(lds, A, cx.tid);
}

__device__ __forceinline__ void mla_unit(const Args& a, const Ctx& cx, LAS unsigned char* lds, int u) {
    const bf16_t* Q = (const bf16_t*)(cx.ws + WS_Q); const bf16_t* KVX = (const bf16_t*)(cx.ws + WS_KVX); const bf16_t* KR = (const bf16_t*)(cx.ws + WS_KR);
    bf16_t* MIX = (bf16_t*)(cx.ws + WS_MIX);
    AttnArgs A;
    A.tab64 = (const f32x2*)(cx.ws + WS_TAB); A.tab32 = A.tab64 + 64 * 16;
    A.qstride = 1536; A.ostride = D; A.scale = 0.10206207261596577f; A.l0 = 0.f; A.m0 = -1e30f;
    if (u < 256) {
        const int b = u >> 7, h = (u >> 3) & 15, qt = u & 7, row0 = TP + b * 1024, q0 = qt * 128, crow0 = T + b * 512;
        A.Q = Q + (size_t)(row0 + q0) * 1536 + h * 96; A.qpos0 = q0; A.qrope = 2; A.nseg = 2;
        A.seg0 = KSeg{KVX + (size_t)crow0 * 2048 + h * 128, 2048, KR + (size_t)crow0 * 32, 32, KVX + (size_t)crow0 * 2048 + h * 128 + 64, 2048, 0, 512, 0, 0};
        A.seg1 = KSeg{KVX + (size_t)row0 * 2048 + h * 128, 2048, KR + (size_t)row0 * 32, 32, KVX + (size_t)row0 * 2048 + h * 128 + 64, 2048, 0, 1024, 0, 0};
        A.O = MIX + (size_t)(row0 + q0) * D + h * 64;
    } else {
        const int v = u - 256, b = v >> 5, h = (v >> 1) & 15, qt = v & 1, row0 = b * 256, q0 = qt * 128;
        A.Q = Q + (size_t)(row0 + q0) * 1536 + h * 96; A.qpos0 = q0; A.qrope = 0; A.nseg = 1;
        A.seg0 = KSeg{KVX + (size_t)row0 * 2048 + h * 128, 2048, KR + (size_t)row0 * 32, 32, KVX + (size_t)row0 * 2048 + h * 128 + 64, 2048, 0, 256, 0, 0};
        A.seg1 = A.seg0;
        A.O = MIX + (size_t)(row0 + q0) * D + h * 64;
    }
    attn_unit<96>(lds, A, cx.tid);
}

constexpr int GL_G = 0;
constexpr int GL_STF = 32768, GL_STB = 51200;
constexpr int GL_LO = 32768, GL_WF = 40960, GL_WB = 45056, GL_BF = 49152, GL_BB = 49408;
constexpr int GL_QF = 69632, GL_KF = 78848, GL_QB = 88064, GL_KB = 97280;
constexpr int GL_VT = 106496;
constexpr int GL_AF = 124928, GL_AB = 134144;

__device__ __forceinline__ void gla_gates(const Args& a, const Ctx& cx, LAS unsigned char* lds, int i, int tok0, int h) {
    const int tid = cx.tid;
    const bf16_t* PROJ = (const bf16_t*)(cx.ws + WS_PROJ);
    LAS float* LO = (LAS float*)(lds + GL_LO); LAS float* WF = (LAS float*)(lds + GL_WF); LAS float* WB = (LAS float*)(lds + GL_WB);
    LAS float* BF = (LAS float*)(lds + GL_BF); LAS float* BB = (LAS float*)(lds + GL_BB);
    LAS float* Gf = (LAS float*)(lds + GL_G); LAS float* Gb = Gf + 4096;
    { const int t = tid >> 3, j0 = (tid & 7) * 4; const u32x2 v = *(const u32x2*)(PROJ + (size_t)(tok0 + t) * NPROJ_PAD + C_LO + j0);
      LO[t * 32 + j0] = bflo(v.x); LO[t * 32 + j0 + 1] = bfhi(v.x); LO[t * 32 + j0 + 2] = bflo(v.y); LO[t * 32 + j0 + 3] = bfhi(v.y); }
    for (int x = tid; x < 1024; x += NTHREADS) { const int r = x >> 6, d = x & 63;
        WF[x] = (a.in[16] + cx.z)[((size_t)i * 16 + r) * 256 + h * 64 + d]; WB[x] = (a.in[18] + cx.z)[((size_t)i * 16 + r) * 256 + h * 64 + d]; }
    if (tid < 64) { BF[tid] = (a.in[17] + cx.z)[i * 256 + h * 64 + tid]; BB[tid] = (a.in[19] + cx.z)[i * 256 + h * 64 + tid]; }
    __syncthreads();
    { const int d = tid & 63, tg = tid >> 6;
      LAS float* SEG = (LAS float*)(lds + GL_LO + 8192 + 8192 + 1024);
      float wf[16], wb[16];
#pragma unroll
      for (int r = 0; r < 16; ++r) { wf[r] = WF[r * 64 + d]; wb[r] = WB[r * 64 + d]; }
      const float bfv = BF[d], bbv = BB[d];
      float gf[8], gb[8];
#pragma unroll
      for (int tt = 0; tt < 8; ++tt) { const int t = tg * 8 + tt; float xf = bfv, xb = bbv;
#pragma unroll
          for (int r = 0; r < 16; ++r) { xf += LO[t * 32 + r] * wf[r]; xb += LO[t * 32 + 16 + r] * wb[r]; }
          gf[tt] = (fminf(xf, 0.f) - log1pf(__expf(-fabsf(xf)))) * (1.f / 16.f); gb[tt] = (fminf(xb, 0.f) - log1pf(__expf(-fabsf(xb)))) * (1.f / 16.f); }
#pragma unroll
      for (int tt = 1; tt < 8; ++tt) gf[tt] += gf[tt - 1];
#pragma unroll
      for (int tt = 6; tt >= 0; --tt) gb[tt] += gb[tt + 1];
      SEG[tg * 64 + d] = gf[7]; SEG[512 + tg * 64 + d] = gb[0];
      __syncthreads();
      float offf = 0.f, offb = 0.f;
#pragma unroll
      for (int q = 0; q < 8; ++q) { const float a_ = SEG[q * 64 + d], b_ = SEG[512 + q * 64 + d]; offf += (q < tg) ? a_ : 0.f; offb += (q > tg) ? b_ : 0.f; }
#pragma unroll
      for (int tt = 0; tt < 8; ++tt) { const int t = tg * 8 + tt; Gf[t * 64 + d] = gf[tt] + offf; Gb[t * 64 + d] = gb[tt] + offb; } }
    __syncthreads();
}

__device__ __forceinline__ void gla_vt_load(const bf16_t* PROJ, int tok0, int h, const int tid, u32x4 (&v)[2]) {
    const int s = tid & 63, e0 = (tid >> 6) * 16;
    const bf16_t* src = PROJ + (size_t)(tok0 + s) * NPROJ_PAD + C_VA + h * 128 + e0;
    v[0] = *(const u32x4*)src; v[1] = *(const u32x4*)(src + 8);
}
__device__ __forceinline__ void gla_vt_store(LAS unsigned char* lds, const int tid, const u32x4 (&vv)[2]) {
    const int s = tid & 63, e0 = (tid >> 6) * 16;
    LAS bf16_t* VT = (LAS bf16_t*)(lds + GL_VT);
#pragma unroll
    for (int q = 0; q < 2; ++q) { const u32x4 v = vv[q]; LAS bf16_t* dst = VT + (e0 + q * 8) * 72 + s;
        dst[0 * 72] = (bf16_t)(v.x & 0xffff); dst[1 * 72] = (bf16_t)(v.x >> 16); dst[2 * 72] = (bf16_t)(v.y & 0xffff); dst[3 * 72] = (bf16_t)(v.y >> 16);
        dst[4 * 72] = (bf16_t)(v.z & 0xffff); dst[5 * 72] = (bf16_t)(v.z >> 16); dst[6 * 72] = (bf16_t)(v.w & 0xffff); dst[7 * 72] = (bf16_t)(v.w >> 16); }
}

__device__ __forceinline__ void gla_local_unit(const Args& a, const Ctx& cx, LAS unsigned char* lds, int i, int u) {
    const int cg_ = u >> 2, h = u & 3, tok0 = cg_ * 64, tid = cx.tid, lane = tid & 63, w = tid >> 6, fr = lane & 15, fq = lane >> 4;
    const bf16_t* PROJ = (const bf16_t*)(cx.ws + WS_PROJ);
    float* LOC = (float*)(cx.ws + WS_LOC); float* DEC = (float*)(cx.ws + WS_DEC);
    u32x4 vpre[2]; gla_vt_load(PROJ, tok0, h, tid, vpre);
    const u32x4 kpre = *(const u32x4*)(PROJ + (size_t)(tok0 + (tid >> 3)) * NPROJ_PAD + C_KA + h * 64 + (tid & 7) * 8);
    __syncthreads();
    gla_gates(a, cx, lds, i, tok0, h);
    LAS float* Gf = (LAS float*)(lds + GL_G); LAS float* Gb = Gf + 4096;
    LAS bf16_t* KTf = (LAS bf16_t*)(lds + GL_KF); LAS bf16_t* KTb = (LAS bf16_t*)(lds + GL_KB);
    LAS bf16_t* VT = (LAS bf16_t*)(lds + GL_VT);
    { const int s = tid >> 3, d0 = (tid & 7) * 8; const u32x4 kv = kpre;
      float k[8]; unpack8(kv, k);
#pragma unroll
      for (int e = 0; e < 8; ++e) { const int d = d0 + e;
          KTf[d * 72 + s] = (bf16_t)f2bf(k[e] * __expf(Gf[63 * 64 + d] - Gf[s * 64 + d]));
          KTb[d * 72 + s] = (bf16_t)f2bf(k[e] * __expf(Gb[d] - Gb[s * 64 + d])); } }
    gla_vt_store(lds, tid, vpre);
    if (tid < 128) { const int dir = tid >> 6, d = tid & 63; DEC[((size_t)(dir * 96 + cg_) * 4 + h) * 64 + d] = __expf(dir ? Gb[d] : Gf[63 * 64 + d]); }
    __syncthreads();
    const int dir = w >> 2, dtile = w & 3;
    const LAS bf16_t* KT = dir ? KTb : KTf;
    bf16x8 af[2];
#pragma unroll
    for (int ks = 0; ks < 2; ++ks) af[ks] = *(const LAS bf16x8*)(KT + (dtile * 16 + fr) * 72 + ks * 32 + fq * 8);
    float* dst = LOC + ((size_t)(dir * 96 + cg_) * 4 + h) * 8192;
#pragma unroll
    for (int et = 0; et < 8; ++et) { f32x4 acc = {0.f, 0.f, 0.f, 0.f};
#pragma unroll
        for (int ks = 0; ks < 2; ++ks) { const bf16x8 bfv = *(const LAS bf16x8*)(VT + (et * 16 + fr) * 72 + ks * 32 + fq * 8); acc = MFMA16(af[ks], bfv, acc); }
#pragma unroll
        for (int j = 0; j < 4; ++j) dst[(dtile * 16 + fq * 4 + j) * 128 + et * 16 + fr] = acc[j]; }
}

__device__ __forceinline__ void gla_out_unit(const Args& a, const Ctx& cx, LAS unsigned char* lds, int i, int u) {
    const int cg_ = u >> 2, h = u & 3, tok0 = cg_ * 64, tid = cx.tid, lane = tid & 63, w = tid >> 6, fr = lane & 15, fq = lane >> 4;
    const bf16_t* PROJ = (const bf16_t*)(cx.ws + WS_PROJ); bf16_t* MIX = (bf16_t*)(cx.ws + WS_MIX);
    const float* LOC = (const float*)(cx.ws + WS_LOC); const float* DEC = (const float*)(cx.ws + WS_DEC);
    u32x4 vpre[2]; gla_vt_load(PROJ, tok0, h, tid, vpre);
    const u32x4 qpre = *(const u32x4*)(PROJ + (size_t)(tok0 + (tid >> 3)) * NPROJ_PAD + C_QA + h * 64 + (tid & 7) * 8);
    const u32x4 kpre = *(const u32x4*)(PROJ + (size_t)(tok0 + (tid >> 3)) * NPROJ_PAD + C_KA + h * 64 + (tid & 7) * 8);
    const bf16_t* gpp = PROJ + (size_t)(tok0 + (tid >> 3)) * NPROJ_PAD + C_GA + h * 128 + (tid & 7) * 16;
    const u32x4 gpre0 = *(const u32x4*)gpp, gpre1 = *(const u32x4*)(gpp + 8);
    __syncthreads();
    gla_gates(a, cx, lds, i, tok0, h);
    LAS float* Gf = (LAS float*)(lds + GL_G); LAS float* Gb = Gf + 4096;
    const bool samp = cg_ >= 64;
    const int b = samp ? (cg_ - 64) >> 4 : cg_ >> 2, c = samp ? (cg_ - 64) & 15 : cg_ & 3, nc = samp ? 16 : 4, cbase = cg_ - c;
    {
        const int d = tid >> 3, e0 = (tid & 7) * 16;
        f32x4 Sf[4], Sb[4];
        if (samp) { const float* s0f = (a.in[2] + cx.z) + ((size_t)((b * 2 + i) * 4 + h)) * 8192 + d * 128 + e0; const float* s0b = (a.in[3] + cx.z) + ((size_t)((b * 2 + i) * 4 + h)) * 8192 + d * 128 + e0;
#pragma unroll
            for (int q = 0; q < 4; ++q) { Sf[q] = *(const f32x4*)(s0f + q * 4); Sb[q] = *(const f32x4*)(s0b + q * 4); } }
        else {
#pragma unroll
            for (int q = 0; q < 4; ++q) { Sf[q] = (f32x4){0.f, 0.f, 0.f, 0.f}; Sb[q] = Sf[q]; } }
        for (int j = 0; j < c; ++j) { const size_t ix = (size_t)(0 * 96 + cbase + j) * 4 + h; const float dec = DEC[ix * 64 + d]; const float* lp = LOC + ix * 8192 + d * 128 + e0;
#pragma unroll
            for (int q = 0; q < 4; ++q) Sf[q] = Sf[q] * dec + *(const f32x4*)(lp + q * 4); }
        for (int j = nc - 1; j > c; --j) { const size_t ix = (size_t)(1 * 96 + cbase + j) * 4 + h; const float dec = DEC[ix * 64 + d]; const float* lp = LOC + ix * 8192 + d * 128 + e0;
#pragma unroll
            for (int q = 0; q < 4; ++q) Sb[q] = Sb[q] * dec + *(const f32x4*)(lp + q * 4); }
        if (!samp) {
            if (c == nc - 1) { const size_t ix = (size_t)(0 * 96 + cg_) * 4 + h; const float dec = DEC[ix * 64 + d]; const float* lp = LOC + ix * 8192 + d * 128 + e0;
                float* o = cx.out + O_SF + ((size_t)((b * 2 + i) * 4 + h)) * 8192 + d * 128 + e0;
#pragma unroll
                for (int q = 0; q < 4; ++q) *(f32x4*)(o + q * 4) = Sf[q] * dec + *(const f32x4*)(lp + q * 4); }
            if (c == 0) { const size_t ix = (size_t)(1 * 96 + cg_) * 4 + h; const float dec = DEC[ix * 64 + d]; const float* lp = LOC + ix * 8192 + d * 128 + e0;
                float* o = cx.out + O_SB + ((size_t)((b * 2 + i) * 4 + h)) * 8192 + d * 128 + e0;
#pragma unroll
                for (int q = 0; q < 4; ++q) *(f32x4*)(o + q * 4) = Sb[q] * dec + *(const f32x4*)(lp + q * 4); }
        }
        LAS bf16_t* STf = (LAS bf16_t*)(lds + GL_STF); LAS bf16_t* STb = (LAS bf16_t*)(lds + GL_STB);
#pragma unroll
        for (int q = 0; q < 4; ++q)
#pragma unroll
            for (int e = 0; e < 4; ++e) { STf[(e0 + q * 4 + e) * 72 + d] = (bf16_t)f2bf(Sf[q][e]); STb[(e0 + q * 4 + e) * 72 + d] = (bf16_t)f2bf(Sb[q][e]); }
    }
    {
        const int t = tid >> 3, d0 = (tid & 7) * 8;
        const u32x4 qv = qpre, kv = kpre;
        float q[8], k[8], o1[8], o2[8], o3[8], o4[8]; unpack8(qv, q); unpack8(kv, k);
#pragma unroll
        for (int e = 0; e < 8; ++e) { const float gf = Gf[t * 64 + d0 + e], gb = Gb[t * 64 + d0 + e];
            o1[e] = q[e] * 0.125f * __expf(gf); o2[e] = k[e] * __expf(-gf); o3[e] = q[e] * 0.125f * __expf(gb); o4[e] = k[e] * __expf(-gb); }
        *(LAS u32x4*)((LAS bf16_t*)(lds + GL_QF) + t * 72 + d0) = pack8(o1);
        *(LAS u32x4*)((LAS bf16_t*)(lds + GL_KF) + t * 72 + d0) = pack8(o2);
        *(LAS u32x4*)((LAS bf16_t*)(lds + GL_QB) + t * 72 + d0) = pack8(o3);
        *(LAS u32x4*)((LAS bf16_t*)(lds + GL_KB) + t * 72 + d0) = pack8(o4);
    }
    gla_vt_store(lds, tid, vpre);
    __syncthreads();
    {
        const int dir = w >> 2, tt = w & 3;
        const LAS bf16_t* Qm = (const LAS bf16_t*)(lds + (dir ? GL_QB : GL_QF)); const LAS bf16_t* Km = (const LAS bf16_t*)(lds + (dir ? GL_KB : GL_KF));
        LAS bf16_t* AT = (LAS bf16_t*)(lds + (dir ? GL_AB : GL_AF));
        bf16x8 af[2];
#pragma unroll
        for (int ks = 0; ks < 2; ++ks) af[ks] = *(const LAS bf16x8*)(Qm + (tt * 16 + fr) * 72 + ks * 32 + fq * 8);
#pragma unroll
        for (int st = 0; st < 4; ++st) { f32x4 acc = {0.f, 0.f, 0.f, 0.f};
#pragma unroll
            for (int ks = 0; ks < 2; ++ks) { const bf16x8 bfv = *(const LAS bf16x8*)(Km + (st * 16 + fr) * 72 + ks * 32 + fq * 8); acc = MFMA16(af[ks], bfv, acc); }
#pragma unroll
            for (int j = 0; j < 4; ++j) { const int t = tt * 16 + fq * 4 + j, s = st * 16 + fr; const bool keep = dir ? (s >= t) : (s <= t);
                AT[t * 72 + s] = (bf16_t)f2bf(keep ? acc[j] : 0.f); } }
    }
    __syncthreads();
    {
        const int tt = w & 3, eg = w >> 2;
        LAS float* OS = (LAS float*)(lds + GL_G);
        const LAS bf16_t* VT = (const LAS bf16_t*)(lds + GL_VT);
        bf16x8 a1[2], a2[2], a3[2], a4[2];
#pragma unroll
        for (int ks = 0; ks < 2; ++ks) { const int off = (tt * 16 + fr) * 72 + ks * 32 + fq * 8;
            a1[ks] = *(const LAS bf16x8*)((const LAS bf16_t*)(lds + GL_QF) + off); a2[ks] = *(const LAS bf16x8*)((const LAS bf16_t*)(lds + GL_AF) + off);
            a3[ks] = *(const LAS bf16x8*)((const LAS bf16_t*)(lds + GL_QB) + off); a4[ks] = *(const LAS bf16x8*)((const LAS bf16_t*)(lds + GL_AB) + off); }
        f32x4 accs[4];
#pragma unroll
        for (int q = 0; q < 4; ++q) { const int et = eg * 4 + q; f32x4 acc = {0.f, 0.f, 0.f, 0.f};
#pragma unroll
            for (int ks = 0; ks < 2; ++ks) { const int off = (et * 16 + fr) * 72 + ks * 32 + fq * 8;
                const bf16x8 b1 = *(const LAS bf16x8*)((const LAS bf16_t*)(lds + GL_STF) + off), b2 = *(const LAS bf16x8*)(VT + off), b3 = *(const LAS bf16x8*)((const LAS bf16_t*)(lds + GL_STB) + off);
                acc = MFMA16(a1[ks], b1, acc); acc = MFMA16(a2[ks], b2, acc); acc = MFMA16(a3[ks], b3, acc); acc = MFMA16(a4[ks], b2, acc); }
            accs[q] = acc; }
#pragma unroll
        for (int q = 0; q < 4; ++q)
#pragma unroll
            for (int j = 0; j < 4; ++j) OS[(tt * 16 + fq * 4 + j) * 128 + (eg * 4 + q) * 16 + fr] = accs[q][j];
    }
    __syncthreads();
    {
        const int t = tid >> 3, e0 = (tid & 7) * 16;
        const LAS float* OS = (const LAS float*)(lds + GL_G);
        float o[16]; float ss = 0.f;
#pragma unroll
        for (int e = 0; e < 16; ++e) { o[e] = OS[t * 128 + e0 + e]; ss += o[e] * o[e]; }
        ss += __shfl_xor(ss, 1); ss += __shfl_xor(ss, 2); ss += __shfl_xor(ss, 4);
        const float rstd = rsqrtf(ss * (1.f / 128.f) + EPS);
        const float* gg = (a.in[20] + cx.z) + i * 128 + e0;
        float gt[16]; unpack8(gpre0, gt); unpack8(gpre1, gt + 8);
#pragma unroll
        for (int e = 0; e < 16; ++e) o[e] = o[e] * rstd * gg[e] * silu_f(gt[e]);
        bf16_t* op = MIX + (size_t)(tok0 + t) * D + h * 128 + e0;
        *(u32x4*)op = pack8(o); *(u32x4*)(op + 8) = pack8(o + 8);
    }
}


#define XB_TMO      128
#define XB_XCNT(j)  (256  + 64 * (j))
#define XB_XSUB(j)  (1280 + 64 * (j))
#define XB_XGEN(j)  (2304 + 64 * (j))
#define XB_TOP      3328
#define XB_TOPGEN   3392
#define XCD_BAR_WORDS 3456
#define XB_SPIN_CAP (1u << 18)
__device__ __forceinline__ unsigned xb_ld(unsigned* p)              { return __hip_atomic_load(p, __ATOMIC_RELAXED, __HIP_MEMORY_SCOPE_AGENT); }
__device__ __forceinline__ unsigned xb_add(unsigned* p, unsigned v) { return __hip_atomic_fetch_add(p, v, __ATOMIC_RELAXED, __HIP_MEMORY_SCOPE_AGENT); }
__device__ __forceinline__ unsigned xb_xcc_id() { return (unsigned)__builtin_amdgcn_s_getreg((3 << 11) | 20) & 0xFu; }
#define XB_SPIN(cond, bar) do { unsigned _sp = 0; while (cond) { __builtin_amdgcn_s_sleep(1); \
    if ((++_sp & 255u) == 0u) { if (xb_ld(&(bar)[XB_TMO])) break; if (_sp > XB_SPIN_CAP) { atomicAdd(&(bar)[XB_TMO], 1u); break; } } } } while (0)
struct XcdBarrier { unsigned* bar; unsigned x; volatile LAS unsigned* st; };
__device__ __forceinline__ XcdBarrier xcd_barrier_post(unsigned* bar, volatile LAS unsigned* st, const int tid) {
    XcdBarrier b; b.bar = bar; b.x = xb_xcc_id(); b.st = st;
    if (tid == 0) (void)xb_add(&bar[XB_XCNT(b.x)], 1u);
    return b;
}
__device__ __forceinline__ void xcd_barrier_complete(unsigned* bar, unsigned x, unsigned& nloc, unsigned& nx) {
    const unsigned G = gridDim.x * gridDim.y * gridDim.z;
    unsigned sum, cnt, mine, sp = 0u;
    for (;;) {
        sum = 0u; cnt = 0u; mine = 0u;
#pragma unroll
        for (unsigned j = 0; j < 16; ++j) { const unsigned c = xb_ld(&bar[XB_XCNT(j)]); sum += c; cnt += (c > 0u) ? 1u : 0u; mine = (j == x) ? c : mine; }
        if (sum == G) break;
        __builtin_amdgcn_s_sleep(1);
        if ((++sp & 255u) == 0u) { if (xb_ld(&bar[XB_TMO])) break; if (sp > XB_SPIN_CAP) { atomicAdd(&bar[XB_TMO], 1u); break; } }
    }
    nloc = mine > 0u ? mine : 1u; nx = cnt > 0u ? cnt : 1u;
}
__device__ __forceinline__ void xcd_barrier(const XcdBarrier& b, const int tid) {
    asm volatile("s_waitcnt vmcnt(0)" ::: "memory");
    __syncthreads();
    if (tid == 0) {
        unsigned* bar = b.bar;
        __builtin_amdgcn_s_waitcnt(0);
        unsigned nloc = b.st[0], nx = b.st[1];
        if (nloc == 0u) { xcd_barrier_complete(bar, b.x, nloc, nx); b.st[0] = nloc; b.st[1] = nx; }
        const unsigned old = xb_add(&bar[XB_XSUB(b.x)], 1u);
        const unsigned gen = old / nloc;
        if (old + 1u == (gen + 1u) * nloc) {
            __builtin_amdgcn_fence(__ATOMIC_RELEASE, "agent");
            asm volatile("s_waitcnt vmcnt(0)" ::: "memory");
            const unsigned og = xb_add(&bar[XB_TOP], 1u);
            const unsigned tg = og / nx;
            if (og + 1u == (tg + 1u) * nx) xb_add(&bar[XB_TOPGEN], 1u);
            else XB_SPIN(xb_ld(&bar[XB_TOPGEN]) == tg, bar);
            __builtin_amdgcn_fence(__ATOMIC_ACQUIRE, "agent");
            asm volatile("s_waitcnt vmcnt(0)" ::: "memory");
        } else {
            XB_SPIN(xb_ld(&bar[XB_TOPGEN]) == gen, bar);
            __builtin_amdgcn_fence(__ATOMIC_ACQUIRE, "agent");
            asm volatile("s_waitcnt vmcnt(0)" ::: "memory");
        }
    }
    __syncthreads();
}

enum { K_PRO = 0, K_PRE, K_G1, K_A1, K_A2, K_DOWN, K_MID, K_UQKV, K_MLA, K_OUTP, K_POST1, K_FF1, K_FF2, K_POST2 };
constexpr int N_PHASES = 2 + 2 * 8 + 2 * 9;
#ifndef EN_MASK
#define EN_MASK 0xFFFFFFFFu
#endif
#define ENB(k) (((EN_MASK) >> (k)) & 1u)
#ifndef DUP_MASK
#define DUP_MASK 0u
#endif
#ifndef BAR_REPS
#define BAR_REPS 1
#endif

__global__ void __launch_bounds__(NTHREADS, 2) mega_fwd(Args args) {
    extern __shared__ __attribute__((aligned(16))) unsigned char lds_raw[];
    LAS unsigned char* lds = (LAS unsigned char*)lds_raw;
    const int lo = args.ph_lo, hi = args.ph_hi;
    const int wave_s = __builtin_amdgcn_readfirstlane((int)(threadIdx.x >> 6));
#define MY_TID(dst) do { int _l; asm volatile("v_mbcnt_lo_u32_b32 %0, -1, 0\n\tv_mbcnt_hi_u32_b32 %0, -1, %0" : "=v"(_l)); dst = wave_s * 64 + _l; } while (0)
    {
        int tid0; MY_TID(tid0);
        volatile LAS unsigned* bst = (volatile LAS unsigned*)(lds + LDS_BYTES - 64);
        if (tid0 < 2) bst[tid0] = 0u;
        __syncthreads();
        (void)xcd_barrier_post((unsigned*)(args.ws + WS_CTL), bst, tid0);
    }
    for (int p = lo; p < hi; ++p) {
        int kind, l;
        if (p == 0) { kind = K_PRO; l = 0; }
        else if (p == 1) { kind = K_PRE; l = 0; }
        else {
            const int q = p - 2, pair = q / 17, r = q - pair * 17;
            if (r < 8) { l = 2 * pair; kind = (r == 0) ? K_G1 : (r == 1) ? K_A1 : (r == 2) ? K_A2 : (r == 3) ? K_OUTP : (r == 4) ? K_POST1 : (r == 5) ? K_FF1 : (r == 6) ? K_FF2 : K_POST2; }
            else { const int r2 = r - 8; l = 2 * pair + 1; kind = (r2 == 0) ? K_DOWN : (r2 == 1) ? K_MID : (r2 == 2) ? K_UQKV : (r2 == 3) ? K_MLA : (r2 == 4) ? K_OUTP : (r2 == 5) ? K_POST1 : (r2 == 6) ? K_FF1 : (r2 == 7) ? K_FF2 : K_POST2; }
        }
        const int reps = ((DUP_MASK >> kind) & 1u) ? 2 : 1;
        for (int rep = 0; rep < reps; ++rep) {
        if (rep) __syncthreads();
        Ctx cx; cx.z = 0; MY_TID(cx.tid); cx.bid = blockIdx.x; cx.G = gridDim.x;
        asm volatile("" : "+s"(cx.z), "+s"(kind), "+s"(l), "+v"(cx.tid), "+s"(cx.bid), "+s"(cx.G));
        cx.ws = args.ws + cx.z; cx.out = args.out + cx.z;
        unsigned char* ws = cx.ws;
        const int i = l >> 1, G = cx.G, bid = cx.bid;
        switch (kind) {
        case K_PRO: if (ENB(0)) prologue(args, cx, lds); break;
        case K_PRE: if (ENB(1)) pre_rows(args, cx, 0); break;
        case K_G1: if (ENB(2)) {
            pg8::Gemm g{(const bf16_t*)(ws + WS_H), (const bf16_t*)(ws + WS_WIN) + (size_t)i * NPROJ_PAD * D, T, NPROJ_PAD, D, D, D, NPROJ_PAD / 256, 0};
            pg8::StaticOrder S; S.init(T, NPROJ_PAD, G, bid);
            pg8::EpiProj E{(bf16_t*)(ws + WS_PROJ), cx.out, i};
            pg8::gemm_phase<pg8::EpiProj, pg8::StaticOrder>(lds, g, S, E, cx.tid);
        } break;
        case K_A1:
            if (G == 256) {
                if (bid < 128) { if (ENB(3)) swa_unit(args, cx, lds, i, bid); if (ENB(4)) gla_local_unit(args, cx, lds, i, bid); }
                else { const int q = bid - 128; if (ENB(3)) { swa_unit(args, cx, lds, i, 128 + 2 * q); swa_unit(args, cx, lds, i, 128 + 2 * q + 1); }
                       if (ENB(4)) { gla_local_unit(args, cx, lds, i, 128 + 2 * q); gla_local_unit(args, cx, lds, i, 128 + 2 * q + 1); } }
            } else { for (int u = bid; u < 768; u += G) { if (u < 384) { if (ENB(3)) swa_unit(args, cx, lds, i, u); } else { if (ENB(4)) gla_local_unit(args, cx, lds, i, u - 384); } } }
            break;
        case K_A2:
            if (G == 256) {
                if (bid < 128) { if (ENB(5)) { gla_out_unit(args, cx, lds, i, 256 + bid); gla_out_unit(args, cx, lds, i, bid); } }
                else { if (ENB(5)) gla_out_unit(args, cx, lds, i, bid); }
            } else { for (int u = bid; u < 384; u += G) if (ENB(5)) gla_out_unit(args, cx, lds, i, u); }
            break;
        case K_MID: if (ENB(7)) mla_mid(args, cx, i); break;
        case K_UQKV: if (ENB(8)) {
            for (int s = 0; s < 2; ++s) {
                pg8::Gemm g;
                if (s == 0) g = pg8::Gemm{(const bf16_t*)(ws + WS_CQ), (const bf16_t*)(ws + WS_WUQ) + (size_t)i * 1536 * 384, T, 1536, 384, 384, 384, 6, 0};
                else        g = pg8::Gemm{(const bf16_t*)(ws + WS_CKV), (const bf16_t*)(ws + WS_WUKV) + (size_t)i * 2048 * 256, T + 1024, 2048, 256, 256, 256, 8, 0};
                pg8::StaticOrder S; S.init(g.M, g.N, G, (s == 0 || G != 256) ? bid : ((bid + 144) & 255));
                pg8::EpiBf16<0> E{s == 0 ? (bf16_t*)(ws + WS_Q) : (bf16_t*)(ws + WS_KVX), g.N};
                pg8::gemm_phase<pg8::EpiBf16<0>, pg8::StaticOrder>(lds, g, S, E, cx.tid);
            }
        } break;
        case K_MLA: if (ENB(9)) {
            if (G == 256) {
                const int xcd = bid & 7, slot = bid >> 3, id = xcd * 4 + (slot >> 3);
                mla_unit(args, cx, lds, id * 8 + (slot & 7));
                mla_unit(args, cx, lds, 256 + 2 * bid);
                mla_unit(args, cx, lds, 256 + 2 * bid + 1);
            } else { for (int u = bid; u < 768; u += G) mla_unit(args, cx, lds, u); }
        } break;
        case K_DOWN: if (ENB(10)) {
            pg8::Gemm g{(const bf16_t*)(ws + WS_H), (const bf16_t*)(ws + WS_WDOWN) + (size_t)i * NDOWN_PAD * D, T, 2 * NDOWN_PAD, D / 2, D, D / 2, NDOWN_PAD / 256, D / 2};
            pg8::EpiF32 E{(float*)(ws + WS_OUT), NDOWN_PAD, NDOWN_PAD / 256, DOWN_SPLIT};
            pg8::StaticOrder S; S.init(g.M, g.N, G, bid);
            pg8::gemm_phase<pg8::EpiF32, pg8::StaticOrder>(lds, g, S, E, cx.tid);
        } break;
        case K_OUTP: case K_FF2: if (ENB(10)) {
            pg8::Gemm g;
            if (kind == K_OUTP) {
                const bf16_t* Wt = (l & 1) ? (const bf16_t*)(ws + WS_WO) + (size_t)i * D * D : (const bf16_t*)(ws + WS_WOUT) + (size_t)i * D * D;
                g = pg8::Gemm{(const bf16_t*)(ws + WS_MIX), Wt, T, 2 * D, D / 2, D, D / 2, 4, D / 2};
            } else {
                g = pg8::Gemm{(const bf16_t*)(ws + WS_U), (const bf16_t*)(ws + WS_WFF2) + (size_t)l * FF * D, T, 2 * D, FF / 2, FF, FF / 2, 4, FF / 2};
            }
            pg8::EpiSplitBf16 E{(bf16_t*)(ws + WS_OUT), D, 4, OUT_SPLIT};
            pg8::StaticOrder S; S.init(g.M, g.N, G, bid);
            pg8::gemm_phase<pg8::EpiSplitBf16, pg8::StaticOrder>(lds, g, S, E, cx.tid);
        } break;
        case K_FF1: if (ENB(12)) {
            pg8::Gemm g{(const bf16_t*)(ws + WS_H), (const bf16_t*)(ws + WS_WFF1) + (size_t)l * FF * D, T, FF, D, D, D, FF / 256, 0};
            pg8::StaticOrder S; S.init(T, FF, G, bid);
            pg8::EpiBf16<1> E{(bf16_t*)(ws + WS_U), FF};
            pg8::gemm_phase<pg8::EpiBf16<1>, pg8::StaticOrder>(lds, g, S, E, cx.tid);
        } break;
        case K_POST1: if (ENB(11)) {
            const float* MODL = (const float*)(ws + WS_MOD) + (size_t)l * 3 * 6144; const float* gN = (args.in[12] + cx.z) + (size_t)l * 4 * D;
            post_rows(args, cx, l == 0, MODL + 2 * D, gN + D, true, gN + 2 * D, MODL + 3 * D, MODL + 4 * D, rep + 1 < reps);
        } break;
        case K_POST2: if (ENB(14)) {
            const float* MODL = (const float*)(ws + WS_MOD) + (size_t)l * 3 * 6144; const float* gN = (args.in[12] + cx.z) + (size_t)l * 4 * D;
            const float* MODN = MODL + 3 * 6144; const float* gNn = gN + 4 * D;
            post_rows(args, cx, false, MODL + 5 * D, gN + 3 * D, l < 3, gNn, MODN, MODN + D, rep + 1 < reps);
        } break;
        default: break;
        }
        }
        if (p + 1 < hi) { if (hi < 0) cg::this_grid().sync(); else { XcdBarrier xb; xb.bar = (unsigned*)(args.ws + WS_CTL); xb.x = xb_xcc_id(); xb.st = (volatile LAS unsigned*)(lds + LDS_BYTES - 64); int tidb; MY_TID(tidb); for (int br = 0; br < BAR_REPS; ++br) xcd_barrier(xb, tidb); } }
    }
}

extern "C" void kernel_launch(void* const* d_in, const int* in_sizes, int n_in, void* d_out, int out_size, void* d_ws, size_t ws_size, hipStream_t stream) {
    static int grid = 0;
    if (grid == 0) {
        int dev = 0, cus = 0, per_cu = 0;
        hipGetDevice(&dev);
        hipDeviceGetAttribute(&cus, hipDeviceAttributeMultiprocessorCount, dev);
        hipFuncSetAttribute((const void*)mega_fwd, hipFuncAttributeMaxDynamicSharedMemorySize, LDS_BYTES);
        hipOccupancyMaxActiveBlocksPerMultiprocessor(&per_cu, (const void*)mega_fwd, NTHREADS, LDS_BYTES);
        if (per_cu < 1) { fprintf(stderr, "kernel_launch: occupancy query says %d blocks per CU\n", per_cu); per_cu = 1; }
        (void)hipGetLastError();
        grid = cus;
        if (ws_size < 256 * MiB) fprintf(stderr, "kernel_launch: workspace too small (%zu)\n", ws_size);
    }
    (void)hipMemsetAsync((char*)d_ws + WS_CTL, 0, CTL_BYTES, stream);
    Args a{};
    for (int i = 0; i < 29; ++i) a.in[i] = (const float*)d_in[i];
    a.out = (float*)d_out; a.ws = (unsigned char*)d_ws;
#if MK_ONE_LAUNCH
    a.ph_lo = 0; a.ph_hi = N_PHASES;
    void* kargs[] = {&a};
    hipError_t e = hipLaunchCooperativeKernel((const void*)mega_fwd, dim3(grid), dim3(NTHREADS), kargs, LDS_BYTES, stream);
    if (e != hipSuccess) fprintf(stderr, "cooperative launch failed: %s (grid %d)\n", hipGetErrorString(e), grid);
#else
    for (int p = 0; p < N_PHASES; ++p) {
        a.ph_lo = p; a.ph_hi = p + 1;
        hipLaunchKernelGGL(mega_fwd, dim3(grid), dim3(NTHREADS), LDS_BYTES, stream, a);
    }
#endif
}
```

Measured before the change: 1.462 ms.

## Batch two query blocks per MLA context unit, pipeline weight transpose loads, cache rope table in LDS

In MLA, each context attention unit now processes two 128-row query blocks (QG=2), so every K/V tile staged in LDS serves 256 queries and the number of context units halves. For SWA context units, one work item now covers both query blocks through two sequential passes. The rotary table used for SWA keys is copied into LDS once per unit, and the KSeg struct is slimmed. Separately, the prologue weight transpose now software-pipelines global loads of the next tile behind the LDS write of the current one, and the modulation GEMV loop is unrolled further. The cost is more registers in the QG=2 path and the prefetch buffer, which could lower occupancy or cause spills.

```diff
diff --git a/kernel.hip b/kernel.hip
--- a/kernel.hip
+++ b/kernel.hip
@@ -249,10 +249,15 @@
 
 #define MFMA16(a, b, c) __builtin_amdgcn_mfma_f32_16x16x32_bf16((a), (b), (c), 0, 0, 0)
 
-__device__ __forceinline__ void transpose_item(const float* W, int K, int N, bf16_t* WT, int npad, int ksub, LAS float* scr, int item, int lane) {
+__device__ __forceinline__ void transpose_load(const float* W, int N, int item, int lane, float (&wv)[32]) {
     const int nblk = N / 32, kb = item / nblk, nb = item % nblk, k0 = 64 * kb, n0 = 32 * nb;
-#pragma unroll 8
-    for (int i = 0; i < 32; ++i) { const int kk = 2 * i + (lane >> 5); scr[kk * 33 + (lane & 31)] = W[(size_t)(k0 + kk) * N + n0 + (lane & 31)]; }
+#pragma unroll
+    for (int i = 0; i < 32; ++i) { const int kk = 2 * i + (lane >> 5); wv[i] = W[(size_t)(k0 + kk) * N + n0 + (lane & 31)]; }
+}
+__device__ __forceinline__ void transpose_finish(int N, bf16_t* WT, int npad, int ksub, LAS float* scr, int item, int lane, const float (&wv)[32]) {
+    const int nblk = N / 32, kb = item / nblk, nb = item % nblk, k0 = 64 * kb, n0 = 32 * nb;
+#pragma unroll
+    for (int i = 0; i < 32; ++i) { const int kk = 2 * i + (lane >> 5); scr[kk * 33 + (lane & 31)] = wv[i]; }
     asm volatile("s_waitcnt lgkmcnt(0)" ::: "memory");
     const int c = lane & 7;
     const int ks = k0 / ksub, kin = k0 - ks * ksub;
@@ -292,7 +297,7 @@
             const int l = it / 48, jb = it % 48, jq = tid & 31, kg = tid >> 5, j = jb * 128 + jq * 4;
             const float* wp = (a.in[10] + cx.z) + ((size_t)l * D + kg * 64) * 6144 + j;
             f32x4 a0 = {0.f, 0.f, 0.f, 0.f}, a1 = a0, a2 = a0;
-#pragma unroll 8
+#pragma unroll 32
             for (int k = 0; k < 64; ++k) { const f32x4 w = *(const f32x4*)(wp + (size_t)k * 6144); const int kk = kg * 64 + k;
                 a0 += w * sc[kk]; a1 += w * sc[D + kk]; a2 += w * sc[2 * D + kk]; }
 #pragma unroll
@@ -309,12 +314,21 @@
     {
         LAS float* scr = (LAS float*)(lds + wave * 16384);
         const int gw = bid * NWAVES + wave, NGW = G * NWAVES;
-        int base = 0;
-        for (int mi = 0; mi < 20; ++mi) {
-            const MatDesc m = get_mat(a, cx, mi);
-            int first = (gw - base) % NGW; if (first < 0) first += NGW;
-            for (int it = first; it < m.items; it += NGW) transpose_item(m.W, m.K, m.N, m.WT, m.npad, m.ksub, scr, it, lane);
-            base += m.items;
+        int mi = 0, base = 0;
+        MatDesc m = get_mat(a, cx, 0);
+        int g = gw;
+        while (mi < 20 && g - base >= m.items) { base += m.items; ++mi; if (mi < 20) m = get_mat(a, cx, mi); }
+        float wv[32];
+        if (mi < 20) transpose_load(m.W, m.N, g - base, lane, wv);
+        while (mi < 20) {
+            const MatDesc mc = m; const int itc = g - base;
+            g += NGW;
+            while (mi < 20 && g - base >= m.items) { base += m.items; ++mi; if (mi < 20) m = get_mat(a, cx, mi); }
+            float wn[32];
+            if (mi < 20) transpose_load(m.W, m.N, g - base, lane, wn);
+            transpose_finish(mc.N, mc.WT, mc.npad, mc.ksub, scr, itc, lane, wv);
+#pragma unroll
+            for (int i = 0; i < 32; ++i) wv[i] = wn[i];
         }
     }
     {
@@ -490,10 +504,16 @@
     }
 }
 
-struct KSeg { const bf16_t* K; int kstride; const bf16_t* K2; int k2stride; const bf16_t* V; int vstride; int k_lo, k_hi; int rope; int mask; };
+struct KSeg { const bf16_t* K; int kstride; const bf16_t* K2; const bf16_t* V; int vstride; int k_lo, k_hi; int flags  ; };
 struct AttnArgs { const bf16_t* Q; int qstride; int qpos0; int qrope  ; int nseg; KSeg seg0, seg1;
-                  float m0, l0, scale; bf16_t* O; int ostride; const f32x2* tab64; const f32x2* tab32; };
-
+                  float m0, l0, scale; bf16_t* O; int ostride; const f32x2* tab64; };
+
+__device__ __forceinline__ u32x4 rope8l(const u32x4 own, const u32x4 partner, int p, const LAS f32x2* tab) {
+    float a[8], b[8], o[8]; unpack8(own, a); unpack8(partner, b);
+#pragma unroll
+    for (int e = 0; e < 8; ++e) { const f32x2 cs = tab[e]; o[e] = p ? (b[e] * cs[1] + a[e] * cs[0]) : (a[e] * cs[0] - b[e] * cs[1]); }
+    return pack8(o);
+}
 __device__ __forceinline__ u32x4 rope8(const u32x4 own, const u32x4 partner, int p, const f32x2* tab) {
     float a[8], b[8], o[8]; unpack8(own, a); unpack8(partner, b);
 #pragma unroll
@@ -501,13 +521,14 @@
     return pack8(o);
 }
 
-template <int DQK>
+template <int DQK, int QG>
 __device__ __forceinline__ void attn_unit(LAS unsigned char* lds, const AttnArgs& A, const int tid) {
     constexpr int KT = 64;
-    constexpr int QS = DQK + 8, VS = KT + 8, NCH = DQK / 8, NKS = DQK / 32, KCH = KT * NCH, KPT = (KCH + NTHREADS - 1) / NTHREADS, VPT = KT / 64, NT = KT / 16;
+    constexpr int QS = DQK + 8, VS = KT + 8, NCH = DQK / 8, NKS = DQK / 32, KCH = KT * NCH, KPT = (KCH + NTHREADS - 1) / NTHREADS, VPT = KT / 64, NT = KT / 16, NQ = 128 * QG;
     LAS bf16_t* Qs = (LAS bf16_t*)lds;
-    LAS bf16_t* Ks = Qs + 128 * QS;
+    LAS bf16_t* Ks = Qs + NQ * QS;
     LAS bf16_t* VT = Ks + 2 * KT * QS;
+    LAS f32x2* TB = (LAS f32x2*)(VT + 2 * 64 * VS);
     const int lane = tid & 63, w = tid >> 6, fr = lane & 15, fq = lane >> 4;
     const int n0 = (A.seg0.k_hi - A.seg0.k_lo) / KT, n1 = (A.nseg > 1) ? ((A.seg1.k_hi - A.seg1.k_lo) / KT) : 0, ntiles = n0 + n1;
     int kkey[KPT], kch[KPT];
@@ -517,20 +538,21 @@
     u32x4 kr[KPT], kp[KPT], vr[VPT]; int pf_kt = 0, pf_rope = 0, pf_mask = 0;
 #define ATT_PREFETCH(j) do { const bool s0_ = (j) < n0; const KSeg S = s0_ ? A.seg0 : A.seg1; const int kt = s0_ ? (A.seg0.k_lo + KT * (j)) : (A.seg1.k_lo + KT * ((j) - n0)); \
         _Pragma("unroll") for (int i = 0; i < KPT; ++i) if (tid + i * NTHREADS < KCH) { const int d0 = kch[i] * 8; \
-            if (DQK == 96 && kch[i] >= 8) kr[i] = *(const u32x4*)(S.K2 + (size_t)(kt + kkey[i]) * S.k2stride + (d0 - 64)); \
-            else { const bf16_t* src = S.K + (size_t)(kt + kkey[i]) * S.kstride; kr[i] = *(const u32x4*)(src + d0); if (DQK == 64 && S.rope) kp[i] = *(const u32x4*)(src + (d0 ^ 16)); } } \
+            if (DQK == 96 && kch[i] >= 8) kr[i] = *(const u32x4*)(S.K2 + (size_t)(kt + kkey[i]) * 32 + (d0 - 64)); \
+            else { const bf16_t* src = S.K + (size_t)(kt + kkey[i]) * S.kstride; kr[i] = *(const u32x4*)(src + d0); if (DQK == 64 && (S.flags & 1)) kp[i] = *(const u32x4*)(src + (d0 ^ 16)); } } \
         _Pragma("unroll") for (int i = 0; i < VPT; ++i) vr[i] = *(const u32x4*)(S.V + (size_t)(kt + vkey + 64 * i) * S.vstride + vch * 8); \
-        pf_kt = kt; pf_rope = S.rope; pf_mask = S.mask; } while (0)
+        pf_kt = kt; pf_rope = S.flags & 1; pf_mask = S.flags & 2; } while (0)
 #define ATT_WRITE(buf) do { LAS bf16_t* Kb = Ks + (buf) * KT * QS; LAS bf16_t* Vb = VT + (buf) * 64 * VS; \
         _Pragma("unroll") for (int i = 0; i < KPT; ++i) if (tid + i * NTHREADS < KCH) { u32x4 v = kr[i]; \
-            if (DQK == 64 && pf_rope) { const int t = pf_kt + kkey[i], ch = kch[i], half = ch >> 2, p = (ch >> 1) & 1, f0 = (ch & 1) * 8, pos = half ? (t & 63) : (t >> 6); v = rope8(v, kp[i], p, A.tab64 + pos * 16 + f0); } \
+            if (DQK == 64 && pf_rope) { const int t = pf_kt + kkey[i], ch = kch[i], half = ch >> 2, p = (ch >> 1) & 1, f0 = (ch & 1) * 8, pos = half ? (t & 63) : (t >> 6); v = rope8l(v, kp[i], p, TB + pos * 16 + f0); } \
             *(LAS u32x4*)(Kb + kkey[i] * QS + kch[i] * 8) = v; } \
         _Pragma("unroll") for (int i = 0; i < VPT; ++i) { LAS bf16_t* dst = Vb + (vch * 8) * VS + vkey + 64 * i; const u32x4 v = vr[i]; \
           dst[0 * VS] = (bf16_t)(v.x & 0xffff); dst[1 * VS] = (bf16_t)(v.x >> 16); dst[2 * VS] = (bf16_t)(v.y & 0xffff); dst[3 * VS] = (bf16_t)(v.y >> 16); \
           dst[4 * VS] = (bf16_t)(v.z & 0xffff); dst[5 * VS] = (bf16_t)(v.z >> 16); dst[6 * VS] = (bf16_t)(v.w & 0xffff); dst[7 * VS] = (bf16_t)(v.w >> 16); } } while (0)
     ATT_PREFETCH(0);
-    __syncthreads();
-    for (int c = tid; c < 128 * NCH; c += NTHREADS) {
+    if (DQK == 64 && A.qrope == 1) { for (int x = tid; x < 64 * 16; x += NTHREADS) TB[x] = A.tab64[x]; }
+    __syncthreads();
+    for (int c = tid; c < NQ * NCH; c += NTHREADS) {
         const int qi = c / NCH, ch = c % NCH, d0 = ch * 8;
         const bf16_t* src = A.Q + (size_t)qi * A.qstride;
         u32x4 v = *(const u32x4*)(src + d0);
@@ -538,116 +560,137 @@
         if (A.qrope == 1) { const int half = ch >> 2, p = (ch >> 1) & 1, f0 = (ch & 1) * 8, pos = half ? (t & 63) : (t >> 6);
             const u32x4 pv = *(const u32x4*)(src + (d0 ^ 16)); v = rope8(v, pv, p, A.tab64 + pos * 16 + f0); }
         else if (A.qrope == 2 && ch >= 8) { const int c2 = ch - 8, half = c2 >> 1, p = c2 & 1, pos = half ? (t & 63) : (t >> 6);
-            const u32x4 pv = *(const u32x4*)(src + 64 + ((c2 ^ 1) * 8)); v = rope8(v, pv, p, A.tab32 + pos * 8); }
+            const u32x4 pv = *(const u32x4*)(src + 64 + ((c2 ^ 1) * 8)); v = rope8(v, pv, p, A.tab64 + 64 * 16 + pos * 8); }
         *(LAS u32x4*)(Qs + qi * QS + d0) = v;
     }
     ATT_WRITE(0);
     int cur_kt = pf_kt, cur_mask = pf_mask;
     if (ntiles > 1) ATT_PREFETCH(1);
     __syncthreads();
-    bf16x8 Qf[NKS];
-#pragma unroll
-    for (int ks = 0; ks < NKS; ++ks) Qf[ks] = *(const LAS bf16x8*)(Qs + (w * 16 + fr) * QS + ks * 32 + fq * 8);
+    bf16x8 Qf[QG][NKS];
+#pragma unroll
+    for (int g = 0; g < QG; ++g)
+#pragma unroll
+        for (int ks = 0; ks < NKS; ++ks) Qf[g][ks] = *(const LAS bf16x8*)(Qs + (g * 128 + w * 16 + fr) * QS + ks * 32 + fq * 8);
     const float scl2 = A.scale * 1.4426950408889634f;
-    float m = (A.m0 > -1e29f) ? A.m0 * 1.4426950408889634f : A.m0, l = (fq == 0) ? A.l0 : 0.f;
-    f32x4 Oa[4];
-#pragma unroll
-    for (int dt = 0; dt < 4; ++dt) Oa[dt] = (f32x4){0.f, 0.f, 0.f, 0.f};
-    const int qp = A.qpos0 + w * 16 + fr;
+    float m[QG], l[QG];
+    f32x4 Oa[QG][4];
+#pragma unroll
+    for (int g = 0; g < QG; ++g) { m[g] = (A.m0 > -1e29f) ? A.m0 * 1.4426950408889634f : A.m0; l[g] = (fq == 0) ? A.l0 : 0.f;
+#pragma unroll
+        for (int dt = 0; dt < 4; ++dt) Oa[g][dt] = (f32x4){0.f, 0.f, 0.f, 0.f}; }
     for (int j = 0; j < ntiles; ++j) {
         const LAS bf16_t* Kb = Ks + (j & 1) * KT * QS; const LAS bf16_t* Vb = VT + (j & 1) * 64 * VS;
-        f32x4 st[NT];
-#pragma unroll
-        for (int nt = 0; nt < NT; ++nt) { st[nt] = (f32x4){0.f, 0.f, 0.f, 0.f};
-#pragma unroll
-            for (int ks = 0; ks < NKS; ++ks) { const bf16x8 kf = *(const LAS bf16x8*)(Kb + (nt * 16 + fr) * QS + ks * 32 + fq * 8); st[nt] = MFMA16(kf, Qf[ks], st[nt]); } }
-        float mx = -1e30f;
-#pragma unroll
-        for (int nt = 0; nt < NT; ++nt)
-#pragma unroll
-            for (int jj = 0; jj < 4; ++jj) { float sc = st[nt][jj] * scl2;
-                if (cur_mask) { const int kpos = cur_kt + nt * 16 + fq * 4 + jj; const int dd = qp - kpos; if (dd > 128 || dd < -128) sc = -1e30f; }
-                st[nt][jj] = sc; mx = fmaxf(mx, sc); }
-        mx = xor16_max(mx); mx = xor32_max(mx);
-        const float mn = fmaxf(m, mx), alpha = __builtin_amdgcn_exp2f(m - mn);
-        float rs = 0.f;
-#pragma unroll
-        for (int nt = 0; nt < NT; ++nt)
-#pragma unroll
-            for (int jj = 0; jj < 4; ++jj) { const float pe = __builtin_amdgcn_exp2f(st[nt][jj] - mn); st[nt][jj] = pe; rs += pe; }
-        l = l * alpha + rs; m = mn;
-#pragma unroll
-        for (int dt = 0; dt < 4; ++dt) Oa[dt] = Oa[dt] * alpha;
-#pragma unroll
-        for (int kk = 0; kk < KT / 32; ++kk) {
-            u32x4 pb; pb.x = cvtpk(st[2 * kk][0], st[2 * kk][1]); pb.y = cvtpk(st[2 * kk][2], st[2 * kk][3]); pb.z = cvtpk(st[2 * kk + 1][0], st[2 * kk + 1][1]); pb.w = cvtpk(st[2 * kk + 1][2], st[2 * kk + 1][3]);
-            const bf16x8 pf = __builtin_bit_cast(bf16x8, pb);
+        f32x4 st[QG][NT];
+#pragma unroll
+        for (int nt = 0; nt < NT; ++nt) {
+#pragma unroll
+            for (int g = 0; g < QG; ++g) st[g][nt] = (f32x4){0.f, 0.f, 0.f, 0.f};
+#pragma unroll
+            for (int ks = 0; ks < NKS; ++ks) { const bf16x8 kf = *(const LAS bf16x8*)(Kb + (nt * 16 + fr) * QS + ks * 32 + fq * 8);
+#pragma unroll
+                for (int g = 0; g < QG; ++g) st[g][nt] = MFMA16(kf, Qf[g][ks], st[g][nt]); } }
+        bf16x8 pf[QG][KT / 32];
+#pragma unroll
+        for (int g = 0; g < QG; ++g) {
+            const int qp = A.qpos0 + g * 128 + w * 16 + fr;
+            float mx = -1e30f;
+#pragma unroll
+            for (int nt = 0; nt < NT; ++nt)
+#pragma unroll
+                for (int jj = 0; jj < 4; ++jj) { float sc = st[g][nt][jj] * scl2;
+                    if (cur_mask) { const int kpos = cur_kt + nt * 16 + fq * 4 + jj; const int dd = qp - kpos; if (dd > 128 || dd < -128) sc = -1e30f; }
+                    st[g][nt][jj] = sc; mx = fmaxf(mx, sc); }
+            mx = xor16_max(mx); mx = xor32_max(mx);
+            const float mn = fmaxf(m[g], mx), alpha = __builtin_amdgcn_exp2f(m[g] - mn);
+            float rs = 0.f;
+#pragma unroll
+            for (int nt = 0; nt < NT; ++nt)
+#pragma unroll
+                for (int jj = 0; jj < 4; ++jj) { const float pe = __builtin_amdgcn_exp2f(st[g][nt][jj] - mn); st[g][nt][jj] = pe; rs += pe; }
+            l[g] = l[g] * alpha + rs; m[g] = mn;
+#pragma unroll
+            for (int dt = 0; dt < 4; ++dt) Oa[g][dt] = Oa[g][dt] * alpha;
+#pragma unroll
+            for (int kk = 0; kk < KT / 32; ++kk) {
+                u32x4 pb; pb.x = cvtpk(st[g][2 * kk][0], st[g][2 * kk][1]); pb.y = cvtpk(st[g][2 * kk][2], st[g][2 * kk][3]); pb.z = cvtpk(st[g][2 * kk + 1][0], st[g][2 * kk + 1][1]); pb.w = cvtpk(st[g][2 * kk + 1][2], st[g][2 * kk + 1][3]);
+                pf[g][kk] = __builtin_bit_cast(bf16x8, pb); }
+        }
+#pragma unroll
+        for (int kk = 0; kk < KT / 32; ++kk)
 #pragma unroll
             for (int dt = 0; dt < 4; ++dt) {
                 const LAS bf16_t* vp = Vb + (dt * 16 + fr) * VS + 32 * kk + fq * 4;
                 const u32x2 v0 = *(const LAS u32x2*)vp, v1 = *(const LAS u32x2*)(vp + 16);
                 const u32x4 vv = {v0.x, v0.y, v1.x, v1.y};
-                Oa[dt] = MFMA16(__builtin_bit_cast(bf16x8, vv), pf, Oa[dt]);
+#pragma unroll
+                for (int g = 0; g < QG; ++g) Oa[g][dt] = MFMA16(__builtin_bit_cast(bf16x8, vv), pf[g][kk], Oa[g][dt]);
             }
-        }
         if (j + 1 < ntiles) { ATT_WRITE((j + 1) & 1); cur_kt = pf_kt; cur_mask = pf_mask; if (j + 2 < ntiles) ATT_PREFETCH(j + 2); }
         __syncthreads();
     }
 #undef ATT_PREFETCH
 #undef ATT_WRITE
-    l = xor16_add(l); l = xor32_add(l);
-    const float inv = 1.f / l;
-    bf16_t* op = A.O + (size_t)(w * 16 + fr) * A.ostride + fq * 4;
-#pragma unroll
-    for (int dt = 0; dt < 4; ++dt) *(u32x2*)(op + dt * 16) = (u32x2){pk2(Oa[dt][0] * inv, Oa[dt][1] * inv), pk2(Oa[dt][2] * inv, Oa[dt][3] * inv)};
+#pragma unroll
+    for (int g = 0; g < QG; ++g) {
+        float lg = xor16_add(l[g]); lg = xor32_add(lg);
+        const float inv = 1.f / lg;
+        bf16_t* op = A.O + (size_t)(g * 128 + w * 16 + fr) * A.ostride + fq * 4;
+#pragma unroll
+        for (int dt = 0; dt < 4; ++dt) *(u32x2*)(op + dt * 16) = (u32x2){pk2(Oa[g][dt][0] * inv, Oa[g][dt][1] * inv), pk2(Oa[g][dt][2] * inv, Oa[g][dt][3] * inv)};
+    }
 }
 
 __device__ __forceinline__ void swa_unit(const Args& a, const Ctx& cx, LAS unsigned char* lds, int i, int u) {
     const bf16_t* PROJ = (const bf16_t*)(cx.ws + WS_PROJ); bf16_t* MIX = (bf16_t*)(cx.ws + WS_MIX);
     AttnArgs A;
-    A.tab64 = (const f32x2*)(cx.ws + WS_TAB); A.tab32 = A.tab64 + 64 * 16;
+    A.tab64 = (const f32x2*)(cx.ws + WS_TAB);
     A.qstride = NPROJ_PAD; A.ostride = D; A.scale = 0.125f; A.l0 = 1.f;
+    int npass, rowq, hq;
     if (u < 128) {
-        const int b = u >> 6, hq = (u >> 3) & 7, qt = u & 7, kv = hq >> 2, row0 = TP + b * 1024, q0 = qt * 128;
-        A.Q = PROJ + (size_t)(row0 + q0) * NPROJ_PAD + C_QB + hq * 64; A.qpos0 = q0; A.qrope = 1; A.nseg = 2;
-        A.m0 = (a.in[21] + cx.z)[i * 8 + hq];
+        const int b = u >> 6, qt = u & 7, row0 = TP + b * 1024, q0 = qt * 128; hq = (u >> 3) & 7; const int kv = hq >> 2;
+        A.qpos0 = q0; A.qrope = 1; A.nseg = 2; npass = 1; rowq = row0 + q0;
         const bf16_t* csk = (const bf16_t*)(cx.ws + WS_CSK) + ((size_t)(i * 2 + b)) * 65536 + kv * 64;
         const bf16_t* csv = (const bf16_t*)(cx.ws + WS_CSV) + ((size_t)(i * 2 + b)) * 65536 + kv * 64;
-        A.seg0 = KSeg{csk, 128, nullptr, 0, csv, 128, 0, 512, 0, 0};
+        A.seg0 = KSeg{csk, 128, nullptr, csv, 128, 0, 512, 0};
         const int lo = q0 - 128 < 0 ? 0 : q0 - 128, hi = q0 + 256 > 1024 ? 1024 : q0 + 256;
-        A.seg1 = KSeg{PROJ + (size_t)row0 * NPROJ_PAD + C_KB + kv * 64, NPROJ_PAD, nullptr, 0, PROJ + (size_t)row0 * NPROJ_PAD + C_VB + kv * 64, NPROJ_PAD, lo, hi, 1, 1};
-        A.O = MIX + (size_t)(row0 + q0) * D + 512 + hq * 64;
+        A.seg1 = KSeg{PROJ + (size_t)row0 * NPROJ_PAD + C_KB + kv * 64, NPROJ_PAD, nullptr, PROJ + (size_t)row0 * NPROJ_PAD + C_VB + kv * 64, NPROJ_PAD, lo, hi, 3};
     } else {
-        const int v = u - 128, b = v >> 4, hq = (v >> 1) & 7, qt = v & 1, kv = hq >> 2, row0 = b * 256, q0 = qt * 128;
-        A.Q = PROJ + (size_t)(row0 + q0) * NPROJ_PAD + C_QB + hq * 64; A.qpos0 = q0; A.qrope = 0; A.nseg = 1;
-        A.m0 = (a.in[21] + cx.z)[i * 8 + hq];
-        A.seg0 = KSeg{PROJ + (size_t)row0 * NPROJ_PAD + C_KB + kv * 64, NPROJ_PAD, nullptr, 0, PROJ + (size_t)row0 * NPROJ_PAD + C_VB + kv * 64, NPROJ_PAD, 0, 256, 0, 0};
+        const int v = u - 128, b = v >> 3, row0 = b * 256; hq = v & 7; const int kv = hq >> 2;
+        A.qpos0 = 0; A.qrope = 0; A.nseg = 1; npass = 2; rowq = row0;
+        A.seg0 = KSeg{PROJ + (size_t)row0 * NPROJ_PAD + C_KB + kv * 64, NPROJ_PAD, nullptr, PROJ + (size_t)row0 * NPROJ_PAD + C_VB + kv * 64, NPROJ_PAD, 0, 256, 0};
         A.seg1 = A.seg0;
-        A.O = MIX + (size_t)(row0 + q0) * D + 512 + hq * 64;
-    }
-    attn_unit<64>(lds, A, cx.tid);
+    }
+    A.m0 = (a.in[21] + cx.z)[i * 8 + hq];
+    for (int ps = 0; ps < npass; ++ps) {
+        A.Q = PROJ + (size_t)(rowq + ps * 128) * NPROJ_PAD + C_QB + hq * 64;
+        A.O = MIX + (size_t)(rowq + ps * 128) * D + 512 + hq * 64;
+        if (ps) A.qpos0 += 128;
+        attn_unit<64, 1>(lds, A, cx.tid);
+    }
 }
 
 __device__ __forceinline__ void mla_unit(const Args& a, const Ctx& cx, LAS unsigned char* lds, int u) {
     const bf16_t* Q = (const bf16_t*)(cx.ws + WS_Q); const bf16_t* KVX = (const bf16_t*)(cx.ws + WS_KVX); const bf16_t* KR = (const bf16_t*)(cx.ws + WS_KR);
     bf16_t* MIX = (bf16_t*)(cx.ws + WS_MIX);
     AttnArgs A;
-    A.tab64 = (const f32x2*)(cx.ws + WS_TAB); A.tab32 = A.tab64 + 64 * 16;
+    A.tab64 = (const f32x2*)(cx.ws + WS_TAB);
     A.qstride = 1536; A.ostride = D; A.scale = 0.10206207261596577f; A.l0 = 0.f; A.m0 = -1e30f;
     if (u < 256) {
         const int b = u >> 7, h = (u >> 3) & 15, qt = u & 7, row0 = TP + b * 1024, q0 = qt * 128, crow0 = T + b * 512;
         A.Q = Q + (size_t)(row0 + q0) * 1536 + h * 96; A.qpos0 = q0; A.qrope = 2; A.nseg = 2;
-        A.seg0 = KSeg{KVX + (size_t)crow0 * 2048 + h * 128, 2048, KR + (size_t)crow0 * 32, 32, KVX + (size_t)crow0 * 2048 + h * 128 + 64, 2048, 0, 512, 0, 0};
-        A.seg1 = KSeg{KVX + (size_t)row0 * 2048 + h * 128, 2048, KR + (size_t)row0 * 32, 32, KVX + (size_t)row0 * 2048 + h * 128 + 64, 2048, 0, 1024, 0, 0};
+        A.seg0 = KSeg{KVX + (size_t)crow0 * 2048 + h * 128, 2048, KR + (size_t)crow0 * 32, KVX + (size_t)crow0 * 2048 + h * 128 + 64, 2048, 0, 512, 0};
+        A.seg1 = KSeg{KVX + (size_t)row0 * 2048 + h * 128, 2048, KR + (size_t)row0 * 32, KVX + (size_t)row0 * 2048 + h * 128 + 64, 2048, 0, 1024, 0};
         A.O = MIX + (size_t)(row0 + q0) * D + h * 64;
+        attn_unit<96, 1>(lds, A, cx.tid);
     } else {
-        const int v = u - 256, b = v >> 5, h = (v >> 1) & 15, qt = v & 1, row0 = b * 256, q0 = qt * 128;
-        A.Q = Q + (size_t)(row0 + q0) * 1536 + h * 96; A.qpos0 = q0; A.qrope = 0; A.nseg = 1;
-        A.seg0 = KSeg{KVX + (size_t)row0 * 2048 + h * 128, 2048, KR + (size_t)row0 * 32, 32, KVX + (size_t)row0 * 2048 + h * 128 + 64, 2048, 0, 256, 0, 0};
+        const int v = u - 256, b = v >> 4, h = v & 15, row0 = b * 256;
+        A.Q = Q + (size_t)row0 * 1536 + h * 96; A.qpos0 = 0; A.qrope = 0; A.nseg = 1;
+        A.seg0 = KSeg{KVX + (size_t)row0 * 2048 + h * 128, 2048, KR + (size_t)row0 * 32, KVX + (size_t)row0 * 2048 + h * 128 + 64, 2048, 0, 256, 0};
         A.seg1 = A.seg0;
-        A.O = MIX + (size_t)(row0 + q0) * D + h * 64;
-    }
-    attn_unit<96>(lds, A, cx.tid);
+        A.O = MIX + (size_t)row0 * D + h * 64;
+        attn_unit<96, 2>(lds, A, cx.tid);
+    }
 }
 
 constexpr int GL_G = 0;
@@ -974,9 +1017,9 @@
         case K_A1:
             if (G == 256) {
                 if (bid < 128) { if (ENB(3)) swa_unit(args, cx, lds, i, bid); if (ENB(4)) gla_local_unit(args, cx, lds, i, bid); }
-                else { const int q = bid - 128; if (ENB(3)) { swa_unit(args, cx, lds, i, 128 + 2 * q); swa_unit(args, cx, lds, i, 128 + 2 * q + 1); }
+                else { const int q = bid - 128; if (ENB(3)) swa_unit(args, cx, lds, i, 128 + q);
                        if (ENB(4)) { gla_local_unit(args, cx, lds, i, 128 + 2 * q); gla_local_unit(args, cx, lds, i, 128 + 2 * q + 1); } }
-            } else { for (int u = bid; u < 768; u += G) { if (u < 384) { if (ENB(3)) swa_unit(args, cx, lds, i, u); } else { if (ENB(4)) gla_local_unit(args, cx, lds, i, u - 384); } } }
+            } else { for (int u = bid; u < 640; u += G) { if (u < 256) { if (ENB(3)) swa_unit(args, cx, lds, i, u); } else { if (ENB(4)) gla_local_unit(args, cx, lds, i, u - 256); } } }
             break;
         case K_A2:
             if (G == 256) {
@@ -999,9 +1042,8 @@
             if (G == 256) {
                 const int xcd = bid & 7, slot = bid >> 3, id = xcd * 4 + (slot >> 3);
                 mla_unit(args, cx, lds, id * 8 + (slot & 7));
-                mla_unit(args, cx, lds, 256 + 2 * bid);
-                mla_unit(args, cx, lds, 256 + 2 * bid + 1);
-            } else { for (int u = bid; u < 768; u += G) mla_unit(args, cx, lds, u); }
+                mla_unit(args, cx, lds, 256 + bid);
+            } else { for (int u = bid; u < 512; u += G) mla_unit(args, cx, lds, u); }
         } break;
         case K_DOWN: if (ENB(10)) {
             pg8::Gemm g{(const bf16_t*)(ws + WS_H), (const bf16_t*)(ws + WS_WDOWN) + (size_t)i * NDOWN_PAD * D, T, 2 * NDOWN_PAD, D / 2, D, D / 2, NDOWN_PAD / 256, D / 2};
```

Result: faster. 1.374 ms (-6.0%).
